# Performance work log

Measured on AMD Instinct MI355X. Metric: run time of the kernel, lower is better.

The kernel has to match this reference:

```python
"""Two-layer interleaved hybrid decoder trunk with Hymba-style meta tokens.

Input  x: (BATCH, SEQ, D_MODEL) float32.
Output:   (BATCH, SEQ, D_MODEL) float32, the residual stream after DEPTH layers
          with the meta-token positions removed.

Layer i uses token mixer (i mod 2): 0 = causal differential attention
(QK-norm + rotary), 1 = causal short gated depthwise convolution.
Every layer: h += mixer(rmsnorm(h)); h += swiglu(rmsnorm(h)).
"""
import math
import jax, jax.numpy as jnp
from jax import lax

D_MODEL = 1024
BATCH = 32
SEQ = 2048
DEPTH = 2

N_MIXERS = 2
N_META = 16
N_HEADS = 8
HEAD_DIM = 64
V_DIM = 2 * HEAD_DIM
QKV_DIM = 3 * N_HEADS * 2 * HEAD_DIM
ROPE_THETA = 10000.0
CONV_WIDTH = 3
D_FF = -(-8 * D_MODEL // (3 * 256)) * 256
Q_BLOCK = 128
EPS = 1e-6
N_ATTN_LAYERS = (DEPTH + 1) // 2
N_CONV_LAYERS = DEPTH // 2


def rms_norm(x, g):
    xf = x.astype(jnp.float32)
    y = xf * lax.rsqrt(jnp.mean(xf * xf, axis=-1, keepdims=True) + EPS)
    return (y * g.astype(jnp.float32)).astype(x.dtype)


def rope_tables(length):
    inv = 1.0 / (ROPE_THETA ** (jnp.arange(0, HEAD_DIM, 2, dtype=jnp.float32) / HEAD_DIM))
    pos = jnp.arange(length, dtype=jnp.float32)
    ang = pos[:, None] * inv[None, :]
    return jnp.cos(ang), jnp.sin(ang)


def apply_rope(x, cos, sin):
    xf = x.astype(jnp.float32)
    x1, x2 = jnp.split(xf, 2, axis=-1)
    out = jnp.concatenate([x1 * cos - x2 * sin, x2 * cos + x1 * sin], axis=-1)
    return out.astype(x.dtype)


def diff_attention(h, w_qkv, q_gain, k_gain, lam_q1, lam_k1, lam_q2, lam_k2,
                   sub_gain, w_o, lambda_init):
    b, length, _ = h.shape
    qkv = h @ w_qkv
    q, k, v = jnp.split(qkv, 3, axis=-1)
    q = q.reshape(b, length, N_HEADS, 2, HEAD_DIM).transpose(0, 2, 3, 1, 4)
    k = k.reshape(b, length, N_HEADS, 2, HEAD_DIM).transpose(0, 2, 3, 1, 4)
    v = v.reshape(b, length, N_HEADS, V_DIM).transpose(0, 2, 1, 3)
    cos, sin = rope_tables(length)
    q = apply_rope(rms_norm(q, q_gain), cos, sin) * (HEAD_DIM ** -0.5)
    k = apply_rope(rms_norm(k, k_gain), cos, sin)
    lam = (jnp.exp(jnp.sum(lam_q1.astype(jnp.float32) * lam_k1.astype(jnp.float32)))
           - jnp.exp(jnp.sum(lam_q2.astype(jnp.float32) * lam_k2.astype(jnp.float32)))
           + lambda_init)
    bounds = [(0, N_META)] + [(s, s + Q_BLOCK) for s in range(N_META, length, Q_BLOCK)]
    outs = []
    for qs, qe in bounds:
        qb = q[:, :, :, qs:qe]
        kb = k[:, :, :, :qe]
        vb = v[:, :, :qe]
        s = jnp.einsum('bhcqd,bhckd->bhcqk', qb, kb).astype(jnp.float32)
        mask = jnp.arange(qs, qe)[:, None] >= jnp.arange(qe)[None, :]
        s = jnp.where(mask, s, -jnp.inf)
        p = jax.nn.softmax(s, axis=-1)
        a = p[:, :, 0] - lam * p[:, :, 1]
        outs.append(jnp.einsum('bhqk,bhkd->bhqd', a.astype(vb.dtype), vb))
    o = jnp.concatenate(outs, axis=2)
    o = rms_norm(o, sub_gain) * (1.0 - lambda_init)
    o = o.transpose(0, 2, 1, 3).reshape(b, length, N_HEADS * V_DIM)
    return o @ w_o


def short_conv(h, w_in, conv_w, w_out):
    bcu = h @ w_in
    gate_b, gate_c, u = jnp.split(bcu, 3, axis=-1)
    z = gate_c * u
    zc = lax.conv_general_dilated(
        z, conv_w.astype(z.dtype), window_strides=(1,),
        padding=[(CONV_WIDTH - 1, 0)],
        dimension_numbers=('NWC', 'WIO', 'NWC'),
        feature_group_count=D_MODEL)
    return (gate_b * zc) @ w_out


def swiglu(h, w_gate_up, w_down):
    g, u = jnp.split(h @ w_gate_up, 2, axis=-1)
    return (jax.nn.silu(g) * u) @ w_down


def setup_inputs(seed: int = 0) -> dict:
    key = jax.random.key(seed)
    ks = jax.random.split(key, 20)
    f32 = jnp.float32
    nrm = lambda k, shape, scale: jax.random.normal(k, shape, f32) * scale
    gain = lambda k, shape: 1.0 + 0.02 * jax.random.normal(k, shape, f32)
    return {
        "x": nrm(ks[0], (BATCH, SEQ, D_MODEL), 1.0),
        "meta_tokens": nrm(ks[1], (N_META, D_MODEL), 1.0),
        "mixer_norm_g": gain(ks[2], (DEPTH, D_MODEL)),
        "ffn_norm_g": gain(ks[3], (DEPTH, D_MODEL)),
        "attn_w_qkv": nrm(ks[4], (N_ATTN_LAYERS, D_MODEL, QKV_DIM), D_MODEL ** -0.5),
        "attn_q_gain": gain(ks[5], (N_ATTN_LAYERS, HEAD_DIM)),
        "attn_k_gain": gain(ks[6], (N_ATTN_LAYERS, HEAD_DIM)),
        "attn_lambda_q1": nrm(ks[7], (N_ATTN_LAYERS, HEAD_DIM), 0.1),
        "attn_lambda_k1": nrm(ks[8], (N_ATTN_LAYERS, HEAD_DIM), 0.1),
        "attn_lambda_q2": nrm(ks[9], (N_ATTN_LAYERS, HEAD_DIM), 0.1),
        "attn_lambda_k2": nrm(ks[10], (N_ATTN_LAYERS, HEAD_DIM), 0.1),
        "attn_sub_gain": gain(ks[11], (N_ATTN_LAYERS, V_DIM)),
        "attn_w_o": nrm(ks[12], (N_ATTN_LAYERS, N_HEADS * V_DIM, D_MODEL), (N_HEADS * V_DIM) ** -0.5),
        "conv_w_in": nrm(ks[13], (N_CONV_LAYERS, D_MODEL, 3 * D_MODEL), D_MODEL ** -0.5),
        "conv_w": nrm(ks[14], (N_CONV_LAYERS, CONV_WIDTH, 1, D_MODEL), CONV_WIDTH ** -0.5),
        "conv_w_out": nrm(ks[15], (N_CONV_LAYERS, D_MODEL, D_MODEL), D_MODEL ** -0.5),
        "ffn_w_gate_up": nrm(ks[16], (DEPTH, D_MODEL, 2 * D_FF), D_MODEL ** -0.5),
        "ffn_w_down": nrm(ks[17], (DEPTH, D_FF, D_MODEL), D_FF ** -0.5),
    }


def reference(x, meta_tokens, mixer_norm_g, ffn_norm_g, attn_w_qkv, attn_q_gain,
              attn_k_gain, attn_lambda_q1, attn_lambda_k1, attn_lambda_q2,
              attn_lambda_k2, attn_sub_gain, attn_w_o, conv_w_in, conv_w,
              conv_w_out, ffn_w_gate_up, ffn_w_down):
    b = x.shape[0]
    meta = jnp.broadcast_to(meta_tokens.astype(x.dtype)[None], (b, N_META, D_MODEL))
    h = jnp.concatenate([meta, x], axis=1)
    for i in range(DEPTH):
        hn = rms_norm(h, mixer_norm_g[i])
        j = i // N_MIXERS
        if i % N_MIXERS == 0:
            lambda_init = 0.8 - 0.6 * math.exp(-0.3 * i)
            h = h + diff_attention(hn, attn_w_qkv[j], attn_q_gain[j], attn_k_gain[j],
                                   attn_lambda_q1[j], attn_lambda_k1[j],
                                   attn_lambda_q2[j], attn_lambda_k2[j],
                                   attn_sub_gain[j], attn_w_o[j], lambda_init)
        else:
            h = h + short_conv(hn, conv_w_in[j], conv_w[j], conv_w_out[j])
        h = h + swiglu(rms_norm(h, ffn_norm_g[i]), ffn_w_gate_up[i], ffn_w_down[i])
    return h[:, N_META:]
```

## Files before the change

kernel.hip:

```cpp
#include <hip/hip_runtime.h>
#include <hip/hip_cooperative_groups.h>
#include <cstdio>
#include <cstdint>
namespace cg = cooperative_groups;
namespace pg8 {
#define PG8_LAS __attribute__((address_space(3)))
typedef unsigned short bf16_t;
typedef short bf16x8 __attribute__((ext_vector_type(8)));
typedef float f32x4 __attribute__((ext_vector_type(4)));
typedef unsigned u32x4 __attribute__((ext_vector_type(4)));
constexpr int BM = 256, BK = 64, HALF = 128, HTB = HALF * BK * 2  , STAGE_BYTES = 8 * HTB, NXCD = 8, WGM = 8;

__host__ __device__ __forceinline__ int lds_byte(int r, int c) { const int st = (r >> 4) * 2 + (c >> 5), rr = r & 15, cc = c & 31, ob = rr * 64 + cc * 2; return st * 1024 + (ob ^ (((ob >> 9) & 1) << 5)); }
__host__ __device__ __forceinline__ void stage_rc(int b, int& R, int& C) { const int st = b / 1024, sb = b % 1024, swz = sb ^ (((sb >> 9) & 1) << 5); R = (st >> 1) * 16 + swz / 64; C = (st & 1) * 32 + (swz % 64) / 2; }
__host__ __device__ __forceinline__ int perm32(int rho) { const int n = rho >> 4, i = rho & 15; return 8 * (i >> 2) + 4 * n + (i & 3); }

struct Unit { int pm, pn; };
struct Gemm { const bf16_t* A; const bf16_t* Bt; int M, N, K; };

struct StaticOrder {
    int nM, nN, nwg, G, c;
    __host__ __device__ void init(int M, int N, int G_, int c_) { nM = M / BM; nN = N / BM; nwg = nM * nN; G = G_; c = c_; }
    __host__ __device__ bool next(int i, Unit& u) const {
        const long L = (long)i * G + c; if (L >= nwg) return false;
        int wgid = (int)L; { const int q = nwg / NXCD, r = nwg % NXCD, xcd = wgid % NXCD, off = wgid / NXCD; wgid = (xcd < r ? xcd * (q + 1) : r * (q + 1) + (xcd - r) * q) + off; }
        const int nig = WGM * nN, gid = wgid / nig, fm = gid * WGM, gsz = (nM - fm) < WGM ? (nM - fm) : WGM;
        u.pm = fm + ((wgid % nig) % gsz); u.pn = (wgid % nig) / gsz; return true;
    }
    __device__ __forceinline__ void a_ready(const Unit&) const {}
    __device__ __forceinline__ void done(const Unit&) const {}
};
__device__ __forceinline__ unsigned cvt_pk_bf16(float lo, float hi) { unsigned r; asm volatile("v_cvt_pk_bf16_f32 %0, %1, %2" : "=v"(r) : "v"(lo), "v"(hi)); return r; }
typedef unsigned u32x2 __attribute__((ext_vector_type(2)));
__device__ __forceinline__ int lane_id_v() { int l; asm volatile("v_mbcnt_lo_u32_b32 %0, -1, 0\n\tv_mbcnt_hi_u32_b32 %0, -1, %0" : "=v"(l)); return l; }
constexpr int LP_ = 2112, PADF_ = 48, LTOK_ = 2064;
constexpr float QSCALE_ = 0.125f * 1.4426950408889634f;
__device__ __forceinline__ float row_rstd(const float* ssp, int row) {
    const f32x4* p = (const f32x4*)(ssp + (size_t)row * 16);
    const f32x4 a = p[0], b = p[1], c = p[2], d = p[3];
    const float s = (((a[0] + a[1]) + (a[2] + a[3])) + ((b[0] + b[1]) + (b[2] + b[3]))) + (((c[0] + c[1]) + (c[2] + c[3])) + ((d[0] + d[1]) + (d[2] + d[3])));
    return rsqrtf(s * (1.0f / 1024.0f) + 1e-6f);
}
__device__ __forceinline__ u32x4 pack8(const f32x4 v0, const f32x4 v1) { u32x4 w; w.x = cvt_pk_bf16(v0[0], v0[1]); w.y = cvt_pk_bf16(v0[2], v0[3]); w.z = cvt_pk_bf16(v1[0], v1[1]); w.w = cvt_pk_bf16(v1[2], v1[3]); return w; }

struct EpiQKV {
    static constexpr bool PERM = true, AFTER_DRAIN = false;
    bf16_t* QKV; const float* ssp; const float* rope; const float* qg; const float* kg;
    __device__ __forceinline__ void operator()(const f32x4 (&acc)[2][2][4][2], const Unit& u, int wr, int wc, int fr, int fq) const {
        const int row0 = u.pm * BM + wr * 64 + fr, pn = u.pn;
        const int colbase = pn * 256 + wc * 64 + 8 * fq;
        if (pn < 8) {
            const float* gp = (pn < 4) ? qg : kg; const float osc = (pn < 4) ? QSCALE_ : 1.0f;
            f32x4 g[2][2];
#pragma unroll
            for (int bj = 0; bj < 2; ++bj)
#pragma unroll
                for (int n = 0; n < 2; ++n) g[bj][n] = *(const f32x4*)(gp + 32 * bj + 8 * fq + 4 * n);
#pragma unroll
            for (int ai = 0; ai < 2; ++ai)
#pragma unroll
                for (int m = 0; m < 4; ++m) {
                    const int row = row0 + ai * HALF + m * 16; const float rs = row_rstd(ssp, row);
                    f32x4 v[2][2]; float ss = 0.f;
#pragma unroll
                    for (int bj = 0; bj < 2; ++bj)
#pragma unroll
                        for (int n = 0; n < 2; ++n) { v[bj][n] = acc[ai][bj][m][n] * rs; const f32x4 x = v[bj][n]; ss += (x[0] * x[0] + x[1] * x[1]) + (x[2] * x[2] + x[3] * x[3]); }
                    ss += __shfl_xor(ss, 16); ss += __shfl_xor(ss, 32);
                    const float rn = rsqrtf(ss * (1.0f / 64.0f) + 1e-6f);
#pragma unroll
                    for (int bj = 0; bj < 2; ++bj)
#pragma unroll
                        for (int n = 0; n < 2; ++n) v[bj][n] = v[bj][n] * rn * g[bj][n];
                    int pos = (row % LP_) - PADF_; pos = pos < 0 ? 0 : pos;
                    const f32x4* rp = (const f32x4*)(rope + ((size_t)pos * 32 + 8 * fq) * 2);
                    f32x4 o1[2], o2[2];
#pragma unroll
                    for (int n = 0; n < 2; ++n) { const f32x4 ca = rp[2 * n], cb = rp[2 * n + 1];
                        const f32x4 x1 = v[0][n], x2 = v[1][n];
                        o1[n][0] = (x1[0] * ca[0] - x2[0] * ca[1]) * osc; o2[n][0] = (x2[0] * ca[0] + x1[0] * ca[1]) * osc;
                        o1[n][1] = (x1[1] * ca[2] - x2[1] * ca[3]) * osc; o2[n][1] = (x2[1] * ca[2] + x1[1] * ca[3]) * osc;
                        o1[n][2] = (x1[2] * cb[0] - x2[2] * cb[1]) * osc; o2[n][2] = (x2[2] * cb[0] + x1[2] * cb[1]) * osc;
                        o1[n][3] = (x1[3] * cb[2] - x2[3] * cb[3]) * osc; o2[n][3] = (x2[3] * cb[2] + x1[3] * cb[3]) * osc; }
                    bf16_t* rowp = QKV + (size_t)row * 3072 + colbase;
                    *(u32x4*)(rowp) = pack8(o1[0], o1[1]); *(u32x4*)(rowp + 32) = pack8(o2[0], o2[1]);
                }
        } else {
#pragma unroll
            for (int ai = 0; ai < 2; ++ai)
#pragma unroll
                for (int m = 0; m < 4; ++m) {
                    const int row = row0 + ai * HALF + m * 16; const float rs = row_rstd(ssp, row);
                    bf16_t* rowp = QKV + (size_t)row * 3072 + colbase;
#pragma unroll
                    for (int bj = 0; bj < 2; ++bj) *(u32x4*)(rowp + 32 * bj) = pack8(acc[ai][bj][m][0] * rs, acc[ai][bj][m][1] * rs);
                }
        }
    }
};
struct EpiGateUp {
    static constexpr bool PERM = true, AFTER_DRAIN = false;
    bf16_t* HID; const float* ssp;
    __device__ __forceinline__ void operator()(const f32x4 (&acc)[2][2][4][2], const Unit& u, int wr, int wc, int fr, int fq) const {
        const int row0 = u.pm * BM + wr * 64 + fr; const int col = u.pn * 128 + wc * 32 + 8 * fq;
#pragma unroll
        for (int ai = 0; ai < 2; ++ai)
#pragma unroll
            for (int m = 0; m < 4; ++m) {
                const int row = row0 + ai * HALF + m * 16; const float rs = row_rstd(ssp, row);
                f32x4 hv[2];
#pragma unroll
                for (int n = 0; n < 2; ++n) { const f32x4 g = acc[ai][0][m][n] * rs, uu = acc[ai][1][m][n] * rs;
#pragma unroll
                    for (int e = 0; e < 4; ++e) { const float sg = __builtin_amdgcn_rcpf(1.0f + __expf(-g[e])); hv[n][e] = g[e] * sg * uu[e]; } }
                *(u32x4*)(HID + (size_t)row * 2816 + col) = pack8(hv[0], hv[1]);
            }
    }
};
struct EpiWin {
    static constexpr bool PERM = true, AFTER_DRAIN = false;
    bf16_t* Z; bf16_t* GB; const float* ssp;
    __device__ __forceinline__ void operator()(const f32x4 (&acc)[2][2][4][2], const Unit& u, int wr, int wc, int fr, int fq) const {
        const int row0 = u.pm * BM + wr * 64 + fr, pn = u.pn;
#pragma unroll
        for (int ai = 0; ai < 2; ++ai)
#pragma unroll
            for (int m = 0; m < 4; ++m) {
                const int row = row0 + ai * HALF + m * 16; const float rs = row_rstd(ssp, row);
                if (pn < 8) {
                    const float rs2 = rs * rs;
                    *(u32x4*)(Z + (size_t)row * 1024 + pn * 128 + wc * 32 + 8 * fq) = pack8(acc[ai][0][m][0] * acc[ai][1][m][0] * rs2, acc[ai][0][m][1] * acc[ai][1][m][1] * rs2);
                } else {
                    bf16_t* rowp = GB + (size_t)row * 1024 + (pn - 8) * 256 + wc * 32 + 8 * fq;
#pragma unroll
                    for (int bj = 0; bj < 2; ++bj) *(u32x4*)(rowp + 128 * bj) = pack8(acc[ai][bj][m][0] * rs, acc[ai][bj][m][1] * rs);
                }
            }
    }
};
template <bool FINAL> struct EpiRes {
    static constexpr bool PERM = true, AFTER_DRAIN = false;
    float* H; bf16_t* XB; float* ssp; float* out;
    __device__ __forceinline__ void operator()(const f32x4 (&acc)[2][2][4][2], const Unit& u, int wr, int wc, int fr, int fq) const {
        const int row0 = u.pm * BM + wr * 64 + fr; const int c0 = u.pn * 256 + wc * 32 + 8 * fq;
#pragma unroll
        for (int ai = 0; ai < 2; ++ai)
#pragma unroll
            for (int m = 0; m < 4; ++m) {
                const int row = row0 + ai * HALF + m * 16; float ss = 0.f;
                const float* hp = H + (size_t)row * 1024 + c0;
                f32x4 nv[2][2];
#pragma unroll
                for (int bj = 0; bj < 2; ++bj) { nv[bj][0] = *(const f32x4*)(hp + 128 * bj) + acc[ai][bj][m][0]; nv[bj][1] = *(const f32x4*)(hp + 128 * bj + 4) + acc[ai][bj][m][1]; }
                if (!FINAL) {
#pragma unroll
                    for (int bj = 0; bj < 2; ++bj) {
                        *(f32x4*)(H + (size_t)row * 1024 + c0 + 128 * bj) = nv[bj][0]; *(f32x4*)(H + (size_t)row * 1024 + c0 + 128 * bj + 4) = nv[bj][1];
                        *(u32x4*)(XB + (size_t)row * 1024 + c0 + 128 * bj) = pack8(nv[bj][0], nv[bj][1]);
#pragma unroll
                        for (int n = 0; n < 2; ++n) { const f32x4 x = nv[bj][n]; ss += (x[0] * x[0] + x[1] * x[1]) + (x[2] * x[2] + x[3] * x[3]); }
                    }
                    ss += __shfl_xor(ss, 16); ss += __shfl_xor(ss, 32);
                    if (fq == 0) ssp[(size_t)row * 16 + 4 * u.pn + wc] = ss;
                } else {
                    const int b = row / LP_, p = row - b * LP_;
                    if (p >= 64) { float* op = out + ((size_t)b * 2048 + (p - 64)) * 1024 + c0;
#pragma unroll
                        for (int bj = 0; bj < 2; ++bj) { *(f32x4*)(op + 128 * bj) = nv[bj][0]; *(f32x4*)(op + 128 * bj + 4) = nv[bj][1]; } }
                }
            }
    }
};
template <class Epi, class Sched, bool ALIGN_EPI = false, bool SP2 = false>
__device__ __forceinline__ void gemm_phase(PG8_LAS unsigned char* lds, const Gemm g, const Sched& S, const Epi& E, const int wid) {
    const int lane = lane_id_v(), tid = wid * 64 + lane, wr = wid >> 2, wc = wid & 3, fr = lane & 15, fq = lane >> 4;
    const int K = g.K, nt = K / BK;
    unsigned voffA[2], voffB[2];
#pragma unroll
    for (int i = 0; i < 2; ++i) { int R, C; stage_rc(tid * 16 + i * 8192, R, C); const int Rb = Epi::PERM ? ((R & ~31) + perm32(R & 31)) : R;
        voffA[i] = (unsigned)(R * K + C) * 2u; voffB[i] = (unsigned)(Rb * K + C) * 2u; }
    const size_t kstep = (size_t)(BK * 2);
    const size_t hstep = (size_t)HALF * K * 2;
    const size_t tstep = 2 * hstep;
    const unsigned ldsw = (unsigned)wid * 1024u;
    const int aoff = lds_byte(wr * 64 + fr, fq * 8), boff = lds_byte(wc * 32 + fr, fq * 8);
#define PG8_SA(b, h) (((b) * 2 + (h)) * HTB)
#define PG8_SB(b, h) ((4 + (b) * 2 + (h)) * HTB)
#define PG8_STAGE(bufoff, gbase, voff) do { _Pragma("unroll") for (int _i = 0; _i < 2; ++_i) \
        __builtin_amdgcn_global_load_lds((const unsigned*)((const char*)(gbase) + (voff)[_i]), (PG8_LAS unsigned*)(lds + (bufoff) + ldsw + _i * 8192), 16, 0, 0); } while (0)
#define PG8_LDA(dst, b, h) do { _Pragma("unroll") for (int m = 0; m < 4; ++m) _Pragma("unroll") for (int k = 0; k < 2; ++k) dst[m][k] = *(const PG8_LAS bf16x8*)(lds + PG8_SA(b, h) + aoff + m * 2048 + k * 1024); } while (0)
#define PG8_LDB(dst, b, h) do { _Pragma("unroll") for (int n = 0; n < 2; ++n) _Pragma("unroll") for (int k = 0; k < 2; ++k) dst[n][k] = *(const PG8_LAS bf16x8*)(lds + PG8_SB(b, h) + boff + n * 2048 + k * 1024); } while (0)
#define PG8_MMA(ai, bj, At, Bt) do { __builtin_amdgcn_s_setprio(1); _Pragma("unroll") for (int m = 0; m < 4; ++m) _Pragma("unroll") for (int n = 0; n < 2; ++n) _Pragma("unroll") for (int k = 0; k < 2; ++k) \
        acc[ai][bj][m][n] = __builtin_amdgcn_mfma_f32_16x16x32_bf16(Bt[n][k], At[m][k], acc[ai][bj][m][n], 0, 0, 0); __builtin_amdgcn_s_setprio(0); } while (0)
#define PG8_WAIT_V(n) asm volatile("s_waitcnt vmcnt(" #n ")" ::: "memory")
#define PG8_WAIT_L(n) asm volatile("s_waitcnt lgkmcnt(" #n ")" ::: "memory")
#define PG8_BAR __builtin_amdgcn_s_barrier()
#define PG8_SCHED __builtin_amdgcn_sched_barrier(0)
    Unit cur, nxt; int ui = 0;
    if (!S.next(0, cur)) return;
    f32x4 acc[2][2][4][2];
#pragma unroll
    for (int a = 0; a < 2; ++a)
#pragma unroll
        for (int b = 0; b < 2; ++b)
#pragma unroll
            for (int m = 0; m < 4; ++m)
#pragma unroll
                for (int n = 0; n < 2; ++n) acc[a][b][m][n] = (f32x4){0.f, 0.f, 0.f, 0.f};
    bf16x8 At[4][2], B0[2][2], B1[2][2];
    const char* cA = (const char*)g.A + (size_t)cur.pm * tstep; const char* cB = (const char*)g.Bt + (size_t)cur.pn * tstep;
    S.a_ready(cur);
    if constexpr (SP2) {
        PG8_STAGE(PG8_SB(0, 0), cB, voffB); PG8_STAGE(PG8_SB(0, 1), cB + hstep, voffB); PG8_STAGE(PG8_SA(0, 0), cA, voffA); PG8_STAGE(PG8_SA(0, 1), cA + hstep, voffA);
        if (wr == 1) PG8_BAR;
        PG8_WAIT_V(2); PG8_BAR;
        PG8_STAGE(PG8_SB(1, 0), cB + kstep, voffB); PG8_STAGE(PG8_SA(1, 0), cA + kstep, voffA); PG8_STAGE(PG8_SB(1, 1), cB + hstep + kstep, voffB);
        PG8_WAIT_V(6); PG8_BAR;
    } else {
        PG8_STAGE(PG8_SB(0, 0), cB, voffB); PG8_STAGE(PG8_SA(0, 0), cA, voffA); PG8_STAGE(PG8_SB(0, 1), cB + hstep, voffB); PG8_STAGE(PG8_SA(0, 1), cA + hstep, voffA);
        if (wr == 1) PG8_BAR;
        PG8_WAIT_V(4); PG8_BAR;
        PG8_STAGE(PG8_SB(1, 0), cB + kstep, voffB); PG8_STAGE(PG8_SA(1, 0), cA + kstep, voffA); PG8_STAGE(PG8_SB(1, 1), cB + hstep + kstep, voffB);
        PG8_WAIT_V(6); PG8_BAR;
    }
    for (;;) {
        const bool has_next = S.next(ui + 1, nxt);
        const char* nA = has_next ? (const char*)g.A + (size_t)nxt.pm * tstep : cA; const char* nB = has_next ? (const char*)g.Bt + (size_t)nxt.pn * tstep : cB;
        for (int t = 0; t < nt; t += 2) {
            const bool last = (t == nt - 2);
            const char* a1 = cA + (size_t)(t + 1) * kstep;
            const char* a2 = last ? nA : cA + (size_t)(t + 2) * kstep; const char* b2 = last ? nB : cB + (size_t)(t + 2) * kstep;
            const char* a3 = a2 + kstep; const char* b3 = b2 + kstep;
            if (last && has_next) S.a_ready(nxt);
            if constexpr (SP2) {
            PG8_LDB(B0, 0, 0); PG8_LDB(B1, 0, 1); PG8_SCHED; PG8_LDA(At, 0, 0); PG8_STAGE(PG8_SA(1, 1), a1 + hstep, voffA);
            PG8_WAIT_V(8); PG8_WAIT_L(0); PG8_BAR; PG8_MMA(0, 0, At, B0); PG8_MMA(0, 1, At, B1); PG8_BAR; PG8_SCHED;
            PG8_LDA(At, 0, 1); PG8_STAGE(PG8_SB(0, 0), b2, voffB); PG8_STAGE(PG8_SB(0, 1), b2 + hstep, voffB); PG8_STAGE(PG8_SA(0, 0), a2, voffA);
            PG8_WAIT_V(8); PG8_WAIT_L(0); PG8_BAR; PG8_MMA(1, 0, At, B0); PG8_MMA(1, 1, At, B1); PG8_BAR; PG8_SCHED;
            PG8_LDB(B0, 1, 0); PG8_LDB(B1, 1, 1); PG8_SCHED; PG8_LDA(At, 1, 0); PG8_STAGE(PG8_SA(0, 1), a2 + hstep, voffA);
            PG8_WAIT_V(8); PG8_WAIT_L(0); PG8_BAR; PG8_MMA(0, 0, At, B0); PG8_MMA(0, 1, At, B1); PG8_BAR; PG8_SCHED;
            PG8_LDA(At, 1, 1); PG8_STAGE(PG8_SB(1, 0), b3, voffB); PG8_STAGE(PG8_SB(1, 1), b3 + hstep, voffB); PG8_STAGE(PG8_SA(1, 0), a3, voffA);
            PG8_WAIT_V(8); PG8_WAIT_L(0); PG8_BAR; PG8_MMA(1, 0, At, B0); PG8_MMA(1, 1, At, B1); PG8_BAR; PG8_SCHED;
            } else {
            PG8_LDB(B0, 0, 0); PG8_SCHED; PG8_LDA(At, 0, 0); PG8_STAGE(PG8_SA(1, 1), a1 + hstep, voffA);
            PG8_WAIT_L(8); PG8_BAR; PG8_WAIT_L(0); PG8_MMA(0, 0, At, B0); PG8_BAR; PG8_SCHED;
            PG8_LDB(B1, 0, 1); PG8_STAGE(PG8_SB(0, 0), b2, voffB);
            PG8_BAR; PG8_WAIT_L(0); PG8_MMA(0, 1, At, B1); PG8_BAR;
            PG8_LDA(At, 0, 1); PG8_STAGE(PG8_SA(0, 0), a2, voffA);
            PG8_BAR; PG8_WAIT_L(0); PG8_MMA(1, 0, At, B0); PG8_BAR; PG8_SCHED;
            PG8_STAGE(PG8_SB(0, 1), b2 + hstep, voffB);
            PG8_WAIT_V(6); PG8_BAR; PG8_MMA(1, 1, At, B1); PG8_BAR;
            PG8_LDB(B0, 1, 0); PG8_SCHED; PG8_LDA(At, 1, 0); PG8_STAGE(PG8_SA(0, 1), a2 + hstep, voffA);
            PG8_WAIT_L(8); PG8_BAR; PG8_WAIT_L(0); PG8_MMA(0, 0, At, B0); PG8_BAR; PG8_SCHED;
            PG8_LDB(B1, 1, 1); PG8_STAGE(PG8_SB(1, 0), b3, voffB);
            PG8_BAR; PG8_WAIT_L(0); PG8_MMA(0, 1, At, B1); PG8_BAR;
            PG8_LDA(At, 1, 1); PG8_STAGE(PG8_SA(1, 0), a3, voffA);
            PG8_BAR; PG8_WAIT_L(0); PG8_MMA(1, 0, At, B0); PG8_BAR; PG8_SCHED;
            PG8_STAGE(PG8_SB(1, 1), b3 + hstep, voffB);
            PG8_WAIT_V(6); PG8_BAR; PG8_MMA(1, 1, At, B1); PG8_BAR;
            }
        }
        if constexpr (ALIGN_EPI) { if (wr == 0) PG8_BAR; }
        if constexpr (!Epi::AFTER_DRAIN) { E(acc, cur, wr, wc, fr, fq); S.done(cur); }
        if (!has_next) break;
#pragma unroll
        for (int a = 0; a < 2; ++a)
#pragma unroll
            for (int b = 0; b < 2; ++b)
#pragma unroll
                for (int m = 0; m < 4; ++m)
#pragma unroll
                    for (int n = 0; n < 2; ++n) acc[a][b][m][n] = (f32x4){0.f, 0.f, 0.f, 0.f};
        cur = nxt; cA = nA; cB = nB; ++ui;
        if constexpr (ALIGN_EPI) { if (wr == 1) PG8_BAR; }
    }
    PG8_WAIT_V(0);
    if constexpr (!ALIGN_EPI) { if (wr == 0) PG8_BAR; }
    PG8_BAR;
    if constexpr (Epi::AFTER_DRAIN) { E.fused(acc, cur, wr, wc, fr, fq, lds, wid, lane); S.done(cur); }
#undef PG8_SA
#undef PG8_SB
#undef PG8_STAGE
#undef PG8_LDA
#undef PG8_LDB
#undef PG8_MMA
#undef PG8_WAIT_V
#undef PG8_WAIT_L
#undef PG8_BAR
#undef PG8_SCHED
}
}
namespace att {
#define LAS __attribute__((address_space(3)))
typedef unsigned short bf16_t;
typedef short bf16x8 __attribute__((ext_vector_type(8)));
typedef short s16x4 __attribute__((ext_vector_type(4)));
typedef float f32x16 __attribute__((ext_vector_type(16)));
typedef float f32x4 __attribute__((ext_vector_type(4)));
typedef unsigned u32x4 __attribute__((ext_vector_type(4)));
constexpr int LP = 2112, PADF = 48, PITCH = 3072;
constexpr int KV_BUF = 32768, V_OFF = 16384, OST_OFF = 65536, OST_PITCH = 272, OST_WAVE = 32 * OST_PITCH, WSF_OFF = OST_OFF + 8 * OST_WAVE, ATT_LDS = WSF_OFF + 8 * 256;
__device__ __forceinline__ int crow(int r, int hi) { return (r & 3) + 8 * (r >> 2) + 4 * hi; }
__device__ __forceinline__ unsigned cvtpk(float lo, float hi) { unsigned r; asm volatile("v_cvt_pk_bf16_f32 %0, %1, %2" : "=v"(r) : "v"(lo), "v"(hi)); return r; }
__device__ __forceinline__ s16x4 vtr(const LAS unsigned char* p) { return __builtin_bit_cast(s16x4, __builtin_amdgcn_ds_read_tr16_b64_v4i16((LAS s16x4*)p)); }

__device__ __forceinline__ void stage_tile(LAS unsigned char* lds, int bufoff, const bf16_t* QKV, long rowbase, int h, int t, int wid, int lane) {
#pragma unroll
    for (int i = 0; i < 2; ++i) {
        const int ci = 2 * wid + i;
        const bf16_t* ks = QKV + (size_t)(rowbase + 64 * t + lane) * PITCH + 1024 + h * 128 + ci * 8;
        __builtin_amdgcn_global_load_lds((const unsigned*)ks, (LAS unsigned*)(lds + bufoff + ci * 1024), 16, 0, 0);
    }
#pragma unroll
    for (int i = 0; i < 2; ++i) {
        const int pi = 2 * wid + i, db = pi >> 2, kg = pi & 3;
        const bf16_t* vs = QKV + (size_t)(rowbase + 64 * t + 16 * kg + (lane >> 2)) * PITCH + 2048 + h * 128 + db * 32 + (lane & 3) * 8;
        __builtin_amdgcn_global_load_lds((const unsigned*)vs, (LAS unsigned*)(lds + bufoff + V_OFF + pi * 1024), 16, 0, 0);
    }
}

__device__ __forceinline__ void attn_unit(LAS unsigned char* lds, const bf16_t* QKV, bf16_t* O, int b, int h, int q0, int nqw, float lam, const float* subg, const int wid) {
    const int lane = pg8::lane_id_v(), r32 = lane & 31, hi = lane >> 5;
    const long rowbase = (long)b * LP;
    const int NT = (q0 + 32 * nqw) >> 6;
    const bool active = wid < nqw;
    const int qabs = q0 + 32 * wid + r32, qfirst = q0 + 32 * wid, qlast = qfirst + 31;
    LAS unsigned char* qw = lds + OST_OFF + wid * OST_WAVE + lane * 16;
    {
        const bf16_t* qp = QKV + (size_t)(rowbase + (active ? qabs : 0)) * PITCH + h * 128 + hi * 8;
#pragma unroll
        for (int j = 0; j < 8; ++j) *(LAS bf16x8*)(qw + j * 1024) = *(const bf16x8*)(qp + (j >> 2) * 64 + (j & 3) * 16);
    }
    f32x16 o[2][4];
#pragma unroll
    for (int c = 0; c < 2; ++c)
#pragma unroll
        for (int db = 0; db < 4; ++db)
#pragma unroll
            for (int r = 0; r < 16; ++r) o[c][db][r] = 0.f;
    float lsum[2] = {0.f, 0.f};
    stage_tile(lds, 0, QKV, rowbase, h, 0, wid, lane);
    for (int t = 0; t < NT; ++t) {
        __syncthreads();
        const int buf = (t & 1) * KV_BUF;
        if (t + 1 < NT) stage_tile(lds, ((t + 1) & 1) * KV_BUF, QKV, rowbase, h, t + 1, wid, lane);
        if (active && 64 * t <= qlast) {
            const bool needmask = (t == 0) || (64 * t + 63 > qfirst);
            const LAS unsigned char* kb = lds + buf + hi * 1024 + r32 * 16;
            const LAS unsigned char* vp = lds + buf + V_OFF + ((lane >> 4) & 1) * 32 + (lane & 3) * 8 + (4 * hi + ((lane & 15) >> 2)) * 64;
            int mhi = qabs - 64 * t - 4 * hi, mlo = PADF - 64 * t - 4 * hi;
            asm volatile("" : "+v"(mhi), "+v"(mlo));
#pragma unroll
            for (int c = 0; c < 2; ++c) {
                f32x16 p0, p1;
#pragma unroll
                for (int r = 0; r < 16; ++r) { p0[r] = 0.f; p1[r] = 0.f; }
#pragma unroll
                for (int d0 = 0; d0 < 4; ++d0) {
                    const bf16x8 k0 = *(const LAS bf16x8*)(kb + (c * 8 + 2 * d0) * 1024);
                    const bf16x8 k1 = *(const LAS bf16x8*)(kb + (c * 8 + 2 * d0) * 1024 + 512);
                    const bf16x8 qv = *(const LAS bf16x8*)(qw + (c * 4 + d0) * 1024);
                    p0 = __builtin_amdgcn_mfma_f32_32x32x16_bf16(k0, qv, p0, 0, 0, 0);
                    p1 = __builtin_amdgcn_mfma_f32_32x32x16_bf16(k1, qv, p1, 0, 0, 0);
                    if (d0 == 1) __builtin_amdgcn_sched_barrier(0);
                }
#pragma unroll
                for (int r = 0; r < 16; ++r) { p0[r] = __builtin_amdgcn_exp2f(p0[r]); p1[r] = __builtin_amdgcn_exp2f(p1[r]); }
                if (needmask) {
#pragma unroll
                    for (int r = 0; r < 16; ++r) { const int cr = (r & 3) + 8 * (r >> 2);
                        if (cr > mhi) p0[r] = 0.f;
                        if (cr + 32 > mhi) p1[r] = 0.f; }
                    if (t == 0) {
#pragma unroll
                        for (int r = 0; r < 16; ++r) { const int cr = (r & 3) + 8 * (r >> 2);
                            if (cr < mlo) p0[r] = 0.f;
                            if (cr + 32 < mlo) p1[r] = 0.f; }
                    }
                }
                float s = 0.f;
#pragma unroll
                for (int r = 0; r < 16; ++r) s += p0[r] + p1[r];
                lsum[c] += s;
                u32x4 pw[4];
                pw[0] = (u32x4){cvtpk(p0[0], p0[1]), cvtpk(p0[2], p0[3]), cvtpk(p0[4], p0[5]), cvtpk(p0[6], p0[7])};
                pw[1] = (u32x4){cvtpk(p0[8], p0[9]), cvtpk(p0[10], p0[11]), cvtpk(p0[12], p0[13]), cvtpk(p0[14], p0[15])};
                pw[2] = (u32x4){cvtpk(p1[0], p1[1]), cvtpk(p1[2], p1[3]), cvtpk(p1[4], p1[5]), cvtpk(p1[6], p1[7])};
                pw[3] = (u32x4){cvtpk(p1[8], p1[9]), cvtpk(p1[10], p1[11]), cvtpk(p1[12], p1[13]), cvtpk(p1[14], p1[15])};
                __builtin_amdgcn_sched_barrier(0);
#pragma unroll
                for (int db = 0; db < 4; ++db) {
#pragma unroll
                    for (int ks = 0; ks < 4; ++ks) {
                        const s16x4 lo = vtr(vp + db * 4096 + ks * 1024), hh = vtr(vp + db * 4096 + ks * 1024 + 512);
                        const bf16x8 vf = (bf16x8){lo[0], lo[1], lo[2], lo[3], hh[0], hh[1], hh[2], hh[3]};
                        o[c][db] = __builtin_amdgcn_mfma_f32_32x32x16_bf16(__builtin_bit_cast(bf16x8, pw[ks]), vf, o[c][db], 0, 0, 0);
                    }
                    __builtin_amdgcn_sched_barrier(0);
                }
            }
        }
    }
    if (active) {
        float l0 = lsum[0], l1 = lsum[1];
        l0 += __shfl_xor(l0, 32); l1 += __shfl_xor(l1, 32);
        LAS float* wsf = (LAS float*)(lds + WSF_OFF) + wid * 64;
        if (hi == 0) { wsf[r32] = l0; wsf[32 + r32] = l1; }
        asm volatile("s_waitcnt lgkmcnt(0)" ::: "memory");
#pragma unroll
        for (int r = 0; r < 16; ++r) { const float a0 = wsf[crow(r, hi)], a1 = wsf[32 + crow(r, hi)];
            const float rl0 = a0 > 0.f ? 1.0f / a0 : 0.f, rl1 = a1 > 0.f ? lam / a1 : 0.f; float s = 0.f;
#pragma unroll
            for (int db = 0; db < 4; ++db) { const float v = o[0][db][r] * rl0 - o[1][db][r] * rl1; o[0][db][r] = v; s += v * v; }
            s += __shfl_xor(s, 1); s += __shfl_xor(s, 2); s += __shfl_xor(s, 4); s += __shfl_xor(s, 8); s += __shfl_xor(s, 16);
            const float rn = rsqrtf(s * (1.0f / 128.0f) + 1e-6f) * 0.8f;
#pragma unroll
            for (int db = 0; db < 4; ++db) o[0][db][r] *= rn; }
        LAS unsigned short* stg = (LAS unsigned short*)(lds + OST_OFF + wid * OST_WAVE);
#pragma unroll
        for (int db = 0; db < 4; ++db) { const float sg = subg[db * 32 + r32];
#pragma unroll
            for (int r = 0; r < 16; ++r) { const unsigned w = cvtpk(o[0][db][r] * sg, 0.f); stg[crow(r, hi) * (OST_PITCH / 2) + db * 32 + r32] = (unsigned short)(w & 0xffffu); } }
        asm volatile("s_waitcnt lgkmcnt(0)" ::: "memory");
        int lsel = lane; asm volatile("" : "+v"(lsel));
        bf16_t* Ow = O + (size_t)(rowbase + qfirst + (lsel >> 4)) * 1024 + h * 128 + (lsel & 15) * 8;
        const LAS unsigned char* sp = (const LAS unsigned char*)stg + (lsel >> 4) * OST_PITCH + (lsel & 15) * 16;
#pragma unroll
        for (int it = 0; it < 8; ++it) { const u32x4 v = *(const LAS u32x4*)(sp + it * 4 * OST_PITCH); *(u32x4*)Ow = v; Ow += 4 * 1024; asm volatile("" : "+v"(Ow)); }
    }
    __syncthreads();
}
}
typedef unsigned short bf16;
typedef unsigned v4u __attribute__((ext_vector_type(4)));
typedef float f32x4 __attribute__((ext_vector_type(4)));
constexpr int NWAVES = 8;
#ifndef MK_PER_PHASE
#define MK_PER_PHASE 0
#endif
constexpr int NPHASE = 11;
constexpr int D = 1024, NB = 32, SEQ = 2048, LTOK = 2064, PADF = 48, LP = 2112, MP = NB * LP;
constexpr int NQKV = 3072, DFF = 2816, NGU = 5632;
constexpr size_t al256(size_t x) { return (x + 255) & ~(size_t)255; }
constexpr size_t WS_WQKV = 0;
constexpr size_t WS_WO   = WS_WQKV + (size_t)NQKV * D * 2;
constexpr size_t WS_WGU0 = WS_WO + (size_t)D * D * 2;
constexpr size_t WS_WD0  = WS_WGU0 + (size_t)NGU * D * 2;
constexpr size_t WS_WIN  = WS_WD0 + (size_t)D * DFF * 2;
constexpr size_t WS_WOUT = WS_WIN + (size_t)NQKV * D * 2;
constexpr size_t WS_WGU1 = WS_WOUT + (size_t)D * D * 2;
constexpr size_t WS_WD1  = WS_WGU1 + (size_t)NGU * D * 2;
constexpr size_t WS_ROPE = WS_WD1 + (size_t)D * DFF * 2;
constexpr size_t WS_SSP  = WS_ROPE + al256((size_t)LTOK * 32 * 2 * 4);
constexpr size_t WS_H    = WS_SSP + (size_t)MP * 16 * 4;
constexpr size_t WS_XB   = WS_H + (size_t)MP * D * 4;
constexpr size_t WS_BIG  = WS_XB + (size_t)MP * D * 2;
constexpr size_t WS_O    = WS_BIG + (size_t)MP * NQKV * 2;
constexpr size_t WS_CTL  = WS_O + (size_t)MP * D * 2;
constexpr size_t CTL_BYTES = 16384;
constexpr size_t WS_END  = WS_CTL + CTL_BYTES;
constexpr int LDS_BYTES = 147456;
static_assert(att::ATT_LDS <= LDS_BYTES && pg8::STAGE_BYTES <= LDS_BYTES, "LDS map");

__device__ __forceinline__ unsigned f2bf(float f) { unsigned u = __builtin_bit_cast(unsigned, f); return (u + 0x7fffu + ((u >> 16) & 1u)) >> 16; }
__device__ __forceinline__ unsigned pk2(float lo, float hi) { return f2bf(lo) | (f2bf(hi) << 16); }
__device__ __forceinline__ float wave_sum(float v) {
#pragma unroll
    for (int o = 1; o < 64; o <<= 1) v += __shfl_xor(v, o);
    return v;
}
__device__ __forceinline__ float wave_max(float v) {
#pragma unroll
    for (int o = 1; o < 64; o <<= 1) v = fmaxf(v, __shfl_xor(v, o));
    return v;
}
__device__ __forceinline__ int col_perm(int mode, int n) {
    if (mode == 1) return (n & ~255) + 128 * ((n >> 5) & 1) + 32 * ((n >> 6) & 3) + (n & 31);
    if (mode == 2) { const int up = n >= DFF ? 1 : 0, j = n - up * DFF; return 256 * (j >> 7) + 128 * up + (j & 127); }
    if (mode == 3) { if (n < 1024) return 2048 + n; const int up = n >= 2048 ? 1 : 0, j = (n - 1024) & 1023; return 256 * (j >> 7) + 128 * up + (j & 127); }
    return n;
}
__device__ __forceinline__ void transpose_item(const float* W, int K, int N, bf16* WT, const float* gain, int mode, LAS float* scr, int item, int lane) {
    const int nblk = N / 32, kb = item / nblk, nb = item % nblk, k0 = 64 * kb, n0 = 32 * nb;
#pragma unroll 8
    for (int i = 0; i < 32; ++i) { const int kk = 2 * i + (lane >> 5); scr[kk * 33 + (lane & 31)] = W[(size_t)(k0 + kk) * N + n0 + (lane & 31)]; }
    asm volatile("s_waitcnt lgkmcnt(0)" ::: "memory");
    const int c = lane & 7;
    float gv[8];
#pragma unroll
    for (int e = 0; e < 8; ++e) gv[e] = gain ? gain[k0 + 8 * c + e] : 1.0f;
#pragma unroll
    for (int j = 0; j < 4; ++j) { const int n = (lane >> 3) + 8 * j; const LAS float* s = scr + (8 * c) * 33 + n;
        v4u o; o.x = pk2(s[0 * 33] * gv[0], s[1 * 33] * gv[1]); o.y = pk2(s[2 * 33] * gv[2], s[3 * 33] * gv[3]); o.z = pk2(s[4 * 33] * gv[4], s[5 * 33] * gv[5]); o.w = pk2(s[6 * 33] * gv[6], s[7 * 33] * gv[7]);
        *(v4u*)(WT + (size_t)col_perm(mode, n0 + n) * K + k0 + 8 * c) = o; }
    asm volatile("s_waitcnt lgkmcnt(0)" ::: "memory");
}
__device__ __forceinline__ void sincos_acc(float angf, float& c, float& s) {
    const double TWO_PI = 6.283185307179586476925286766559;
    double a = (double)angf; const double n = rint(a / TWO_PI); double r = a - n * TWO_PI;
    const double r2 = r * r; double cs = 1.0, sn = r, tc = 1.0, ts = r;
#pragma unroll 1
    for (int k = 1; k <= 14; ++k) { tc = -tc * r2 / (double)((2 * k - 1) * (2 * k)); ts = -ts * r2 / (double)((2 * k) * (2 * k + 1)); cs += tc; sn += ts; }
    c = (float)cs; s = (float)sn;
}

#define XB_TMO      128
#define XB_XCNT(j)  (256  + 64 * (j))
#define XB_XSUB(j)  (1280 + 64 * (j))
#define XB_XGEN(j)  (2304 + 64 * (j))
#define XB_TOP      3328
#define XB_TOPGEN   3392
#define XCD_BAR_WORDS 3456
#define XB_SPIN_CAP (1u << 18)

__device__ __forceinline__ unsigned xb_ld(unsigned* p)              { return __hip_atomic_load(p, __ATOMIC_RELAXED, __HIP_MEMORY_SCOPE_AGENT); }
__device__ __forceinline__ unsigned xb_add(unsigned* p, unsigned v) { return __hip_atomic_fetch_add(p, v, __ATOMIC_RELAXED, __HIP_MEMORY_SCOPE_AGENT); }
__device__ __forceinline__ unsigned xb_xcc_id() { return (unsigned)__builtin_amdgcn_s_getreg((3 << 11) | 20) & 0xFu; }
#define XB_SPIN(cond, bar) do { unsigned _sp = 0; while (cond) { __builtin_amdgcn_s_sleep(1); \
    if ((++_sp & 255u) == 0u) { if (xb_ld(&(bar)[XB_TMO])) break; if (_sp > XB_SPIN_CAP) { atomicAdd(&(bar)[XB_TMO], 1u); break; } } } } while (0)

struct XcdBarrier {
    unsigned* bar; unsigned x;
    volatile LAS unsigned* st;
};

__device__ __forceinline__ XcdBarrier xcd_barrier_post(unsigned* bar, volatile LAS unsigned* st) {
    XcdBarrier b; b.bar = bar; b.x = xb_xcc_id(); b.st = st;
    if (threadIdx.x == 0) (void)xb_add(&bar[XB_XCNT(b.x)], 1u);
    return b;
}
__device__ __forceinline__ void xcd_barrier_complete(unsigned* bar, unsigned x, unsigned& nloc, unsigned& nx) {
    const unsigned G = gridDim.x * gridDim.y * gridDim.z;
    unsigned sum, cnt, mine, sp = 0u;
    for (;;) {
        sum = 0u; cnt = 0u; mine = 0u;
#pragma unroll
        for (unsigned j = 0; j < 16; ++j) { const unsigned c = xb_ld(&bar[XB_XCNT(j)]); sum += c; cnt += (c > 0u) ? 1u : 0u; mine = (j == x) ? c : mine; }
        if (sum == G) break;
        __builtin_amdgcn_s_sleep(1);
        if ((++sp & 255u) == 0u) { if (xb_ld(&bar[XB_TMO])) break; if (sp > XB_SPIN_CAP) { atomicAdd(&bar[XB_TMO], 1u); break; } }
    }
    nloc = mine > 0u ? mine : 1u; nx = cnt > 0u ? cnt : 1u;
}

__device__ __forceinline__ void xcd_barrier(const XcdBarrier& b) {
    asm volatile("s_waitcnt vmcnt(0)" ::: "memory");
    __syncthreads();
    if (threadIdx.x == 0) {
        unsigned* bar = b.bar;
        __builtin_amdgcn_s_waitcnt(0);
        unsigned nloc = b.st[0], nx = b.st[1];
        if (nloc == 0u) { xcd_barrier_complete(bar, b.x, nloc, nx); b.st[0] = nloc; b.st[1] = nx; }
        const unsigned old = xb_add(&bar[XB_XSUB(b.x)], 1u);
        const unsigned gen = old / nloc;
        if (old + 1u == (gen + 1u) * nloc) {
            __builtin_amdgcn_fence(__ATOMIC_RELEASE, "agent");
            asm volatile("s_waitcnt vmcnt(0)" ::: "memory");
            const unsigned og = xb_add(&bar[XB_TOP], 1u);
            const unsigned tg = og / nx;
            if (og + 1u == (tg + 1u) * nx) xb_add(&bar[XB_TOPGEN], 1u);
            else XB_SPIN(xb_ld(&bar[XB_TOPGEN]) == tg, bar);
            __builtin_amdgcn_fence(__ATOMIC_ACQUIRE, "agent");
            xb_add(&bar[XB_XGEN(b.x)], 1u);
            asm volatile("s_waitcnt vmcnt(0)" ::: "memory");
        } else {
            XB_SPIN(xb_ld(&bar[XB_XGEN(b.x)]) == gen, bar);
            __builtin_amdgcn_fence(__ATOMIC_ACQUIRE, "agent");
            asm volatile("s_waitcnt vmcnt(0)" ::: "memory");
        }
    }
    __syncthreads();
}

constexpr int MISC_OFF = LDS_BYTES - 64;
struct Args { const float* in[18]; float* out; unsigned char* ws; int ph_lo, ph_hi; };

__device__ __forceinline__ void prologue(const Args& a, LAS unsigned char* lds, int wave, int lane, int gw, int NGW) {
    unsigned char* ws = a.ws;
    LAS float* scr = (LAS float*)(lds + wave * 16384);
    const float* mix_g = a.in[2]; const float* ffn_g = a.in[3];
    constexpr int I_QKV = (D / 64) * (NQKV / 32), I_O = (D / 64) * (D / 32), I_GU = (D / 64) * (NGU / 32), I_DN = (DFF / 64) * (D / 32);
    constexpr int NITEMS = 2 * I_QKV + 2 * I_O + 2 * I_GU + 2 * I_DN;
    for (int it = gw; it < NITEMS; it += NGW) {
        int r = it;
        if (r < I_QKV) { transpose_item(a.in[4], D, NQKV, (bf16*)(ws + WS_WQKV), mix_g, 1, scr, r, lane); continue; } r -= I_QKV;
        if (r < I_O)   { transpose_item(a.in[12], D, D, (bf16*)(ws + WS_WO), nullptr, 0, scr, r, lane); continue; } r -= I_O;
        if (r < I_GU)  { transpose_item(a.in[16], D, NGU, (bf16*)(ws + WS_WGU0), ffn_g, 2, scr, r, lane); continue; } r -= I_GU;
        if (r < I_DN)  { transpose_item(a.in[17], DFF, D, (bf16*)(ws + WS_WD0), nullptr, 0, scr, r, lane); continue; } r -= I_DN;
        if (r < I_QKV) { transpose_item(a.in[13], D, NQKV, (bf16*)(ws + WS_WIN), mix_g + D, 3, scr, r, lane); continue; } r -= I_QKV;
        if (r < I_O)   { transpose_item(a.in[15], D, D, (bf16*)(ws + WS_WOUT), nullptr, 0, scr, r, lane); continue; } r -= I_O;
        if (r < I_GU)  { transpose_item(a.in[16] + (size_t)D * NGU, D, NGU, (bf16*)(ws + WS_WGU1), ffn_g + D, 2, scr, r, lane); continue; } r -= I_GU;
        transpose_item(a.in[17] + (size_t)DFF * D, DFF, D, (bf16*)(ws + WS_WD1), nullptr, 0, scr, r, lane);
    }
    { float* rope = (float*)(ws + WS_ROPE);
      for (int e = gw * 64 + lane; e < LTOK * 32; e += NGW * 64) { const int pos = e >> 5, i = e & 31;
          const float inv = (float)exp(-9.210340371976184 * (double)(2 * i) / 64.0);
          const float ang = (float)pos * inv; float c, s; sincos_acc(ang, c, s); rope[2 * e] = c; rope[2 * e + 1] = s; } }
    { const float* x = a.in[0]; const float* meta = a.in[1]; float* H = (float*)(ws + WS_H); bf16* XB = (bf16*)(ws + WS_XB); float* ssp = (float*)(ws + WS_SSP);
      for (int m = gw; m < MP; m += NGW) { const int b = m / LP, p = m - b * LP;
          const float* src = p < PADF ? nullptr : (p < 64 ? meta + (size_t)(p - PADF) * D : x + ((size_t)b * SEQ + (p - 64)) * D);
          f32x4 v[4]; float s = 0.f;
#pragma unroll
          for (int j = 0; j < 4; ++j) { v[j] = src ? *((const f32x4*)src + 64 * j + lane) : (f32x4){0.f, 0.f, 0.f, 0.f}; s += (v[j][0] * v[j][0] + v[j][1] * v[j][1]) + (v[j][2] * v[j][2] + v[j][3] * v[j][3]); }
          s = wave_sum(s);
#pragma unroll
          for (int j = 0; j < 4; ++j) { *((f32x4*)(H + (size_t)m * D) + 64 * j + lane) = v[j];
              *((unsigned long long*)(XB + (size_t)m * D) + 64 * j + lane) = (unsigned long long)pk2(v[j][0], v[j][1]) | ((unsigned long long)pk2(v[j][2], v[j][3]) << 32); }
          if (lane < 16) ssp[(size_t)m * 16 + lane] = lane == 0 ? s : 0.f; } }
}
__device__ __forceinline__ void conv_phase(const Args& a, int lane, int gw, int NGW) {
    const bf16* Z = (const bf16*)(a.ws + WS_BIG); const bf16* GB = Z + (size_t)MP * D; bf16* Y = (bf16*)(a.ws + WS_O); const float* cw = a.in[14];
    for (int it = gw; it < (MP / 16) * 2; it += NGW) {
        const int rb = it >> 1, col = (it & 1) * 512 + lane * 8, row0 = rb * 16, p0 = row0 % LP;
        float w0[8], w1[8], w2[8], zm2[8], zm1[8];
#pragma unroll
        for (int e = 0; e < 8; ++e) { w0[e] = cw[col + e]; w1[e] = cw[D + col + e]; w2[e] = cw[2 * D + col + e]; zm2[e] = 0.f; zm1[e] = 0.f; }
        if (p0 != 0) { const v4u a2 = *(const v4u*)(Z + (size_t)(row0 - 2) * D + col), a1 = *(const v4u*)(Z + (size_t)(row0 - 1) * D + col);
#pragma unroll
            for (int e = 0; e < 4; ++e) { zm2[2 * e] = __uint_as_float(a2[e] << 16); zm2[2 * e + 1] = __uint_as_float(a2[e] & 0xffff0000u); zm1[2 * e] = __uint_as_float(a1[e] << 16); zm1[2 * e + 1] = __uint_as_float(a1[e] & 0xffff0000u); } }
#pragma unroll 4
        for (int i = 0; i < 16; ++i) { const size_t off = (size_t)(row0 + i) * D + col; const v4u zz = *(const v4u*)(Z + off), gg = *(const v4u*)(GB + off);
            float z[8], g[8], y[8];
#pragma unroll
            for (int e = 0; e < 4; ++e) { z[2 * e] = __uint_as_float(zz[e] << 16); z[2 * e + 1] = __uint_as_float(zz[e] & 0xffff0000u); g[2 * e] = __uint_as_float(gg[e] << 16); g[2 * e + 1] = __uint_as_float(gg[e] & 0xffff0000u); }
#pragma unroll
            for (int e = 0; e < 8; ++e) { y[e] = g[e] * (w0[e] * zm2[e] + w1[e] * zm1[e] + w2[e] * z[e]); zm2[e] = zm1[e]; zm1[e] = z[e]; }
            v4u o; o.x = pk2(y[0], y[1]); o.y = pk2(y[2], y[3]); o.z = pk2(y[4], y[5]); o.w = pk2(y[6], y[7]);
            *(v4u*)(Y + off) = o; }
    }
}

__global__ void __launch_bounds__(NWAVES * 64, 2) mega_fwd(Args args) {
    extern __shared__ __attribute__((aligned(16))) unsigned char lds_raw[];
    LAS unsigned char* lds = (LAS unsigned char*)lds_raw;
    cg::grid_group grid = cg::this_grid();
    const int wave = __builtin_amdgcn_readfirstlane(threadIdx.x >> 6);
    const int G = gridDim.x, gw = blockIdx.x * NWAVES + wave, NGW = G * NWAVES;
    unsigned char* ws = args.ws;
    float* H = (float*)(ws + WS_H); bf16* XB = (bf16*)(ws + WS_XB); float* SSP = (float*)(ws + WS_SSP); bf16* BIG = (bf16*)(ws + WS_BIG); bf16* OB = (bf16*)(ws + WS_O);
    const int lo = args.ph_lo, hi = args.ph_hi;
    if (threadIdx.x < 16) ((LAS unsigned*)(lds + MISC_OFF))[threadIdx.x] = 0u;
    __syncthreads();
    XcdBarrier bar = xcd_barrier_post((unsigned*)(ws + WS_CTL), (volatile LAS unsigned*)(lds + MISC_OFF));
#ifndef PHASE_MASK
#define PHASE_MASK 0x7ff
#endif
#define IN(k) (((PHASE_MASK >> (k)) & 1) && lo <= (k) && (k) < hi)
#define SEAM(k) do { if (IN(k) && IN((k) + 1)) { if ((k) == 0) grid.sync(); else xcd_barrier(bar); } } while (0)
    if (IN(0)) { prologue(args, lds, wave, pg8::lane_id_v(), gw, NGW); }
    SEAM(0);
    if (IN(1)) {
        pg8::Gemm g{XB, (const bf16*)(ws + WS_WQKV), MP, NQKV, D}; pg8::StaticOrder S; S.init(MP, NQKV, G, (int)blockIdx.x);
        pg8::EpiQKV E{BIG, SSP, (const float*)(ws + WS_ROPE), args.in[5], args.in[6]};
        pg8::gemm_phase<pg8::EpiQKV, pg8::StaticOrder, true, true>(lds, g, S, E, wave);
    }
    SEAM(1);
    if (IN(2)) {
        const int lane = pg8::lane_id_v();
        float s1 = wave_sum(args.in[7][lane] * args.in[8][lane]), s2 = wave_sum(args.in[9][lane] * args.in[10][lane]);
        const float lam = expf(s1) - expf(s2) + 0.2f;
        for (int bh = blockIdx.x; bh < NB * 8; bh += G) { const int b = bh >> 3, h = bh & 7;
#pragma unroll 1
            for (int j = -1; j < 8; ++j) att::attn_unit(lds, BIG, OB, b, h, j < 0 ? 0 : 64 + 256 * j, j < 0 ? 2 : 8, lam, args.in[11], wave); }
    }
    SEAM(2);
    if (IN(3)) {
        pg8::Gemm g{OB, (const bf16*)(ws + WS_WO), MP, D, D}; pg8::StaticOrder S; S.init(MP, D, G, (int)blockIdx.x);
        pg8::EpiRes<false> E{H, XB, SSP, nullptr};
        pg8::gemm_phase<pg8::EpiRes<false>, pg8::StaticOrder, true, true>(lds, g, S, E, wave);
    }
    SEAM(3);
    if (IN(4)) {
        pg8::Gemm g{XB, (const bf16*)(ws + WS_WGU0), MP, NGU, D}; pg8::StaticOrder S; S.init(MP, NGU, G, (int)blockIdx.x);
        pg8::EpiGateUp E{BIG, SSP};
        pg8::gemm_phase<pg8::EpiGateUp, pg8::StaticOrder, true, true>(lds, g, S, E, wave);
    }
    SEAM(4);
    if (IN(5)) {
        pg8::Gemm g{BIG, (const bf16*)(ws + WS_WD0), MP, D, DFF}; pg8::StaticOrder S; S.init(MP, D, G, (int)blockIdx.x);
        pg8::EpiRes<false> E{H, XB, SSP, nullptr};
        pg8::gemm_phase<pg8::EpiRes<false>, pg8::StaticOrder, true, true>(lds, g, S, E, wave);
    }
    SEAM(5);
    if (IN(6)) {
        pg8::Gemm g{XB, (const bf16*)(ws + WS_WIN), MP, NQKV, D}; pg8::StaticOrder S; S.init(MP, NQKV, G, (int)blockIdx.x);
        pg8::EpiWin E{BIG, BIG + (size_t)MP * D, SSP};
        pg8::gemm_phase<pg8::EpiWin, pg8::StaticOrder, true, true>(lds, g, S, E, wave);
    }
    SEAM(6);
    if (IN(7)) { conv_phase(args, pg8::lane_id_v(), gw, NGW); }
    SEAM(7);
    if (IN(8)) {
        pg8::Gemm g{OB, (const bf16*)(ws + WS_WOUT), MP, D, D}; pg8::StaticOrder S; S.init(MP, D, G, (int)blockIdx.x);
        pg8::EpiRes<false> E{H, XB, SSP, nullptr};
        pg8::gemm_phase<pg8::EpiRes<false>, pg8::StaticOrder, true, true>(lds, g, S, E, wave);
    }
    SEAM(8);
    if (IN(9)) {
        pg8::Gemm g{XB, (const bf16*)(ws + WS_WGU1), MP, NGU, D}; pg8::StaticOrder S; S.init(MP, NGU, G, (int)blockIdx.x);
        pg8::EpiGateUp E{BIG, SSP};
        pg8::gemm_phase<pg8::EpiGateUp, pg8::StaticOrder, true, true>(lds, g, S, E, wave);
    }
    SEAM(9);
    if (IN(10)) {
        pg8::Gemm g{BIG, (const bf16*)(ws + WS_WD1), MP, D, DFF}; pg8::StaticOrder S; S.init(MP, D, G, (int)blockIdx.x);
        pg8::EpiRes<true> E{H, nullptr, nullptr, args.out};
        pg8::gemm_phase<pg8::EpiRes<true>, pg8::StaticOrder, true, true>(lds, g, S, E, wave);
    }
#undef IN
#undef SEAM
}

extern "C" void kernel_launch(void* const* d_in, const int* in_sizes, int n_in, void* d_out, int out_size, void* d_ws, size_t ws_size, hipStream_t stream) {
    static int grid = 0;
    if (grid == 0) {
        if (n_in != 18 || ws_size < WS_END) { fprintf(stderr, "kernel_launch: need 18 inputs and %zu bytes of workspace (got %d, %zu)\n", (size_t)WS_END, n_in, ws_size); grid = -1; return; }
        int dev = 0, cus = 0, per_cu = 0;
        hipGetDevice(&dev); hipDeviceGetAttribute(&cus, hipDeviceAttributeMultiprocessorCount, dev);
        if (hipFuncSetAttribute((const void*)mega_fwd, hipFuncAttributeMaxDynamicSharedMemorySize, LDS_BYTES) != hipSuccess) { fprintf(stderr, "kernel_launch: hipFuncSetAttribute failed\n"); grid = -1; return; }
        if (hipOccupancyMaxActiveBlocksPerMultiprocessor(&per_cu, (const void*)mega_fwd, NWAVES * 64, LDS_BYTES) != hipSuccess || per_cu < 1) { fprintf(stderr, "kernel_launch: occupancy query says %d\n", per_cu); per_cu = 1; }
        (void)hipGetLastError();
        grid = cus * per_cu;
    }
    if (grid < 0) return;
    Args a{};
    for (int i = 0; i < 18; ++i) a.in[i] = (const float*)d_in[i];
    a.out = (float*)d_out; a.ws = (unsigned char*)d_ws;
#if MK_PER_PHASE
    for (int p = 0; p < NPHASE; ++p) { a.ph_lo = p; a.ph_hi = p + 1; hipLaunchKernelGGL(mega_fwd, dim3(grid), dim3(NWAVES * 64), LDS_BYTES, stream, a); }
#else
    a.ph_lo = 0; a.ph_hi = NPHASE;
    if (hipMemsetAsync((char*)d_ws + WS_CTL, 0, CTL_BYTES, stream) != hipSuccess) { fprintf(stderr, "kernel_launch: memset failed\n"); return; }
    void* kargs[] = {&a};
    hipError_t e = hipLaunchCooperativeKernel((const void*)mega_fwd, dim3(grid), dim3(NWAVES * 64), kargs, LDS_BYTES, stream);
    if (e != hipSuccess) fprintf(stderr, "kernel_launch: cooperative launch failed: %s (grid %d)\n", hipGetErrorString(e), grid);
#endif
}
```

Before: 4.805 ms.

## Factor shared meta-token rows out of per-batch GEMMs into skinny side computations

The meta tokens are identical across the batch and, being causal, depend only on themselves. This change computes their path once with small skinny GEMMs and scalar epilogues in new phases. The main token GEMMs then shrink from 2112 padded rows per batch element to 2048, with attention and conv reading precomputed meta K/V and conv history from the workspace. In exchange it adds extra phases and grid barriers plus a single-block serial meta computation, and it adds a PROBE_DUP debug hook.

```diff
diff --git a/kernel.hip b/kernel.hip
--- a/kernel.hip
+++ b/kernel.hip
@@ -33,7 +33,7 @@
 __device__ __forceinline__ unsigned cvt_pk_bf16(float lo, float hi) { unsigned r; asm volatile("v_cvt_pk_bf16_f32 %0, %1, %2" : "=v"(r) : "v"(lo), "v"(hi)); return r; }
 typedef unsigned u32x2 __attribute__((ext_vector_type(2)));
 __device__ __forceinline__ int lane_id_v() { int l; asm volatile("v_mbcnt_lo_u32_b32 %0, -1, 0\n\tv_mbcnt_hi_u32_b32 %0, -1, %0" : "=v"(l)); return l; }
-constexpr int LP_ = 2112, PADF_ = 48, LTOK_ = 2064;
+constexpr int LP_ = 2048, NMETA_ = 16;
 constexpr float QSCALE_ = 0.125f * 1.4426950408889634f;
 __device__ __forceinline__ float row_rstd(const float* ssp, int row) {
     const f32x4* p = (const f32x4*)(ssp + (size_t)row * 16);
@@ -72,7 +72,7 @@
                     for (int bj = 0; bj < 2; ++bj)
 #pragma unroll
                         for (int n = 0; n < 2; ++n) v[bj][n] = v[bj][n] * rn * g[bj][n];
-                    int pos = (row % LP_) - PADF_; pos = pos < 0 ? 0 : pos;
+                    const int pos = (row % LP_) + NMETA_;
                     const f32x4* rp = (const f32x4*)(rope + ((size_t)pos * 32 + 8 * fq) * 2);
                     f32x4 o1[2], o2[2];
 #pragma unroll
@@ -140,7 +140,7 @@
 };
 template <bool FINAL> struct EpiRes {
     static constexpr bool PERM = true, AFTER_DRAIN = false;
-    float* H; bf16_t* XB; float* ssp; float* out;
+    const float* base; float* H; bf16_t* XB; float* ssp; float* out;
     __device__ __forceinline__ void operator()(const f32x4 (&acc)[2][2][4][2], const Unit& u, int wr, int wc, int fr, int fq) const {
         const int row0 = u.pm * BM + wr * 64 + fr; const int c0 = u.pn * 256 + wc * 32 + 8 * fq;
 #pragma unroll
@@ -148,7 +148,7 @@
 #pragma unroll
             for (int m = 0; m < 4; ++m) {
                 const int row = row0 + ai * HALF + m * 16; float ss = 0.f;
-                const float* hp = H + (size_t)row * 1024 + c0;
+                const float* hp = base + (size_t)row * 1024 + c0;
                 f32x4 nv[2][2];
 #pragma unroll
                 for (int bj = 0; bj < 2; ++bj) { nv[bj][0] = *(const f32x4*)(hp + 128 * bj) + acc[ai][bj][m][0]; nv[bj][1] = *(const f32x4*)(hp + 128 * bj + 4) + acc[ai][bj][m][1]; }
@@ -163,10 +163,9 @@
                     ss += __shfl_xor(ss, 16); ss += __shfl_xor(ss, 32);
                     if (fq == 0) ssp[(size_t)row * 16 + 4 * u.pn + wc] = ss;
                 } else {
-                    const int b = row / LP_, p = row - b * LP_;
-                    if (p >= 64) { float* op = out + ((size_t)b * 2048 + (p - 64)) * 1024 + c0;
-#pragma unroll
-                        for (int bj = 0; bj < 2; ++bj) { *(f32x4*)(op + 128 * bj) = nv[bj][0]; *(f32x4*)(op + 128 * bj + 4) = nv[bj][1]; } }
+                    float* op = out + (size_t)row * 1024 + c0;
+#pragma unroll
+                    for (int bj = 0; bj < 2; ++bj) { *(f32x4*)(op + 128 * bj) = nv[bj][0]; *(f32x4*)(op + 128 * bj + 4) = nv[bj][1]; }
                 }
             }
     }
@@ -298,28 +297,29 @@
 typedef float f32x16 __attribute__((ext_vector_type(16)));
 typedef float f32x4 __attribute__((ext_vector_type(4)));
 typedef unsigned u32x4 __attribute__((ext_vector_type(4)));
-constexpr int LP = 2112, PADF = 48, PITCH = 3072;
+constexpr int LP = 2048, PADF = 48, PITCH = 3072;
 constexpr int KV_BUF = 32768, V_OFF = 16384, OST_OFF = 65536, OST_PITCH = 272, OST_WAVE = 32 * OST_PITCH, WSF_OFF = OST_OFF + 8 * OST_WAVE, ATT_LDS = WSF_OFF + 8 * 256;
 __device__ __forceinline__ int crow(int r, int hi) { return (r & 3) + 8 * (r >> 2) + 4 * hi; }
 __device__ __forceinline__ unsigned cvtpk(float lo, float hi) { unsigned r; asm volatile("v_cvt_pk_bf16_f32 %0, %1, %2" : "=v"(r) : "v"(lo), "v"(hi)); return r; }
 __device__ __forceinline__ s16x4 vtr(const LAS unsigned char* p) { return __builtin_bit_cast(s16x4, __builtin_amdgcn_ds_read_tr16_b64_v4i16((LAS s16x4*)p)); }
 
-__device__ __forceinline__ void stage_tile(LAS unsigned char* lds, int bufoff, const bf16_t* QKV, long rowbase, int h, int t, int wid, int lane) {
+__device__ __forceinline__ void stage_tile(LAS unsigned char* lds, int bufoff, const bf16_t* QKV, const bf16_t* MQKV, long rowbase, int h, int t, int wid, int lane) {
+    const bf16_t* src = (t == 0) ? MQKV : QKV + (size_t)(rowbase + 64 * (t - 1)) * PITCH;
 #pragma unroll
     for (int i = 0; i < 2; ++i) {
         const int ci = 2 * wid + i;
-        const bf16_t* ks = QKV + (size_t)(rowbase + 64 * t + lane) * PITCH + 1024 + h * 128 + ci * 8;
+        const bf16_t* ks = src + (size_t)lane * PITCH + 1024 + h * 128 + ci * 8;
         __builtin_amdgcn_global_load_lds((const unsigned*)ks, (LAS unsigned*)(lds + bufoff + ci * 1024), 16, 0, 0);
     }
 #pragma unroll
     for (int i = 0; i < 2; ++i) {
         const int pi = 2 * wid + i, db = pi >> 2, kg = pi & 3;
-        const bf16_t* vs = QKV + (size_t)(rowbase + 64 * t + 16 * kg + (lane >> 2)) * PITCH + 2048 + h * 128 + db * 32 + (lane & 3) * 8;
+        const bf16_t* vs = src + (size_t)(16 * kg + (lane >> 2)) * PITCH + 2048 + h * 128 + db * 32 + (lane & 3) * 8;
         __builtin_amdgcn_global_load_lds((const unsigned*)vs, (LAS unsigned*)(lds + bufoff + V_OFF + pi * 1024), 16, 0, 0);
     }
 }
 
-__device__ __forceinline__ void attn_unit(LAS unsigned char* lds, const bf16_t* QKV, bf16_t* O, int b, int h, int q0, int nqw, float lam, const float* subg, const int wid) {
+__device__ __forceinline__ void attn_unit(LAS unsigned char* lds, const bf16_t* QKV, const bf16_t* MQKV, bf16_t* O, int b, int h, int q0, int nqw, float lam, const float* subg, const int wid) {
     const int lane = pg8::lane_id_v(), r32 = lane & 31, hi = lane >> 5;
     const long rowbase = (long)b * LP;
     const int NT = (q0 + 32 * nqw) >> 6;
@@ -327,7 +327,7 @@
     const int qabs = q0 + 32 * wid + r32, qfirst = q0 + 32 * wid, qlast = qfirst + 31;
     LAS unsigned char* qw = lds + OST_OFF + wid * OST_WAVE + lane * 16;
     {
-        const bf16_t* qp = QKV + (size_t)(rowbase + (active ? qabs : 0)) * PITCH + h * 128 + hi * 8;
+        const bf16_t* qp = QKV + (size_t)(rowbase + (active ? qabs - 64 : 0)) * PITCH + h * 128 + hi * 8;
 #pragma unroll
         for (int j = 0; j < 8; ++j) *(LAS bf16x8*)(qw + j * 1024) = *(const bf16x8*)(qp + (j >> 2) * 64 + (j & 3) * 16);
     }
@@ -339,11 +339,11 @@
 #pragma unroll
             for (int r = 0; r < 16; ++r) o[c][db][r] = 0.f;
     float lsum[2] = {0.f, 0.f};
-    stage_tile(lds, 0, QKV, rowbase, h, 0, wid, lane);
+    stage_tile(lds, 0, QKV, MQKV, rowbase, h, 0, wid, lane);
     for (int t = 0; t < NT; ++t) {
         __syncthreads();
         const int buf = (t & 1) * KV_BUF;
-        if (t + 1 < NT) stage_tile(lds, ((t + 1) & 1) * KV_BUF, QKV, rowbase, h, t + 1, wid, lane);
+        if (t + 1 < NT) stage_tile(lds, ((t + 1) & 1) * KV_BUF, QKV, MQKV, rowbase, h, t + 1, wid, lane);
         if (active && 64 * t <= qlast) {
             const bool needmask = (t == 0) || (64 * t + 63 > qfirst);
             const LAS unsigned char* kb = lds + buf + hi * 1024 + r32 * 16;
@@ -423,7 +423,7 @@
             for (int r = 0; r < 16; ++r) { const unsigned w = cvtpk(o[0][db][r] * sg, 0.f); stg[crow(r, hi) * (OST_PITCH / 2) + db * 32 + r32] = (unsigned short)(w & 0xffffu); } }
         asm volatile("s_waitcnt lgkmcnt(0)" ::: "memory");
         int lsel = lane; asm volatile("" : "+v"(lsel));
-        bf16_t* Ow = O + (size_t)(rowbase + qfirst + (lsel >> 4)) * 1024 + h * 128 + (lsel & 15) * 8;
+        bf16_t* Ow = O + (size_t)(rowbase + qfirst - 64 + (lsel >> 4)) * 1024 + h * 128 + (lsel & 15) * 8;
         const LAS unsigned char* sp = (const LAS unsigned char*)stg + (lsel >> 4) * OST_PITCH + (lsel & 15) * 16;
 #pragma unroll
         for (int it = 0; it < 8; ++it) { const u32x4 v = *(const LAS u32x4*)(sp + it * 4 * OST_PITCH); *(u32x4*)Ow = v; Ow += 4 * 1024; asm volatile("" : "+v"(Ow)); }
@@ -434,12 +434,17 @@
 typedef unsigned short bf16;
 typedef unsigned v4u __attribute__((ext_vector_type(4)));
 typedef float f32x4 __attribute__((ext_vector_type(4)));
+typedef short bf16x8 __attribute__((ext_vector_type(8)));
 constexpr int NWAVES = 8;
 #ifndef MK_PER_PHASE
 #define MK_PER_PHASE 0
 #endif
-constexpr int NPHASE = 11;
-constexpr int D = 1024, NB = 32, SEQ = 2048, LTOK = 2064, PADF = 48, LP = 2112, MP = NB * LP;
+constexpr int NPHASE = 13;
+#ifndef PROBE_DUP
+#define PROBE_DUP -1
+#endif
+#define REPS(k) for (int rep_ = 0; rep_ < ((PROBE_DUP) == (k) ? 2 : 1); ++rep_)
+constexpr int D = 1024, NB = 32, SEQ = 2048, LTOK = 2064, NMETA = 16, LP = 2048, MP = NB * LP;
 constexpr int NQKV = 3072, DFF = 2816, NGU = 5632;
 constexpr size_t al256(size_t x) { return (x + 255) & ~(size_t)255; }
 constexpr size_t WS_WQKV = 0;
@@ -456,7 +461,19 @@
 constexpr size_t WS_XB   = WS_H + (size_t)MP * D * 4;
 constexpr size_t WS_BIG  = WS_XB + (size_t)MP * D * 2;
 constexpr size_t WS_O    = WS_BIG + (size_t)MP * NQKV * 2;
-constexpr size_t WS_CTL  = WS_O + (size_t)MP * D * 2;
+constexpr size_t WS_MXB  = WS_O + (size_t)MP * D * 2;
+constexpr size_t WS_MRS  = WS_MXB + 16 * 1024 * 2;
+constexpr size_t WS_MC1  = WS_MRS + 256;
+constexpr size_t WS_MQKV = WS_MC1 + 16 * 3072 * 4;
+constexpr size_t WS_MOM  = WS_MQKV + 64 * 3072 * 2;
+constexpr size_t WS_MC2  = WS_MOM + 16 * 1024 * 2;
+constexpr size_t WS_MC3  = WS_MC2 + 16 * 1024 * 4;
+constexpr size_t WS_MH1  = WS_MC3 + 16 * 5632 * 4;
+constexpr size_t WS_MHID = WS_MH1 + 16 * 1024 * 4;
+constexpr size_t WS_MC4  = WS_MHID + 16 * 2816 * 2;
+constexpr size_t WS_MC5  = WS_MC4 + 16 * 1024 * 4;
+constexpr size_t WS_MZ   = WS_MC5 + 16 * 2048 * 4;
+constexpr size_t WS_CTL  = WS_MZ + 16 * 1024 * 2;
 constexpr size_t CTL_BYTES = 16384;
 constexpr size_t WS_END  = WS_CTL + CTL_BYTES;
 constexpr int LDS_BYTES = 147456;
@@ -596,17 +613,123 @@
       for (int e = gw * 64 + lane; e < LTOK * 32; e += NGW * 64) { const int pos = e >> 5, i = e & 31;
           const float inv = (float)exp(-9.210340371976184 * (double)(2 * i) / 64.0);
           const float ang = (float)pos * inv; float c, s; sincos_acc(ang, c, s); rope[2 * e] = c; rope[2 * e + 1] = s; } }
-    { const float* x = a.in[0]; const float* meta = a.in[1]; float* H = (float*)(ws + WS_H); bf16* XB = (bf16*)(ws + WS_XB); float* ssp = (float*)(ws + WS_SSP);
-      for (int m = gw; m < MP; m += NGW) { const int b = m / LP, p = m - b * LP;
-          const float* src = p < PADF ? nullptr : (p < 64 ? meta + (size_t)(p - PADF) * D : x + ((size_t)b * SEQ + (p - 64)) * D);
+    { const float* x = a.in[0]; bf16* XB = (bf16*)(ws + WS_XB); float* ssp = (float*)(ws + WS_SSP);
+      for (int m = gw; m < MP; m += NGW) {
+          const float* src = x + (size_t)m * D;
           f32x4 v[4]; float s = 0.f;
 #pragma unroll
-          for (int j = 0; j < 4; ++j) { v[j] = src ? *((const f32x4*)src + 64 * j + lane) : (f32x4){0.f, 0.f, 0.f, 0.f}; s += (v[j][0] * v[j][0] + v[j][1] * v[j][1]) + (v[j][2] * v[j][2] + v[j][3] * v[j][3]); }
+          for (int j = 0; j < 4; ++j) { v[j] = *((const f32x4*)src + 64 * j + lane); s += (v[j][0] * v[j][0] + v[j][1] * v[j][1]) + (v[j][2] * v[j][2] + v[j][3] * v[j][3]); }
           s = wave_sum(s);
 #pragma unroll
-          for (int j = 0; j < 4; ++j) { *((f32x4*)(H + (size_t)m * D) + 64 * j + lane) = v[j];
-              *((unsigned long long*)(XB + (size_t)m * D) + 64 * j + lane) = (unsigned long long)pk2(v[j][0], v[j][1]) | ((unsigned long long)pk2(v[j][2], v[j][3]) << 32); }
+          for (int j = 0; j < 4; ++j) *((unsigned long long*)(XB + (size_t)m * D) + 64 * j + lane) = (unsigned long long)pk2(v[j][0], v[j][1]) | ((unsigned long long)pk2(v[j][2], v[j][3]) << 32);
           if (lane < 16) ssp[(size_t)m * 16 + lane] = lane == 0 ? s : 0.f; } }
+    { const float* meta = a.in[1]; bf16* MXB = (bf16*)(ws + WS_MXB); float* mrs = (float*)(ws + WS_MRS);
+      if (gw < NMETA) { const int m = gw; const float* src = meta + (size_t)m * D; f32x4 v[4]; float s = 0.f;
+#pragma unroll
+          for (int j = 0; j < 4; ++j) { v[j] = *((const f32x4*)src + 64 * j + lane); s += (v[j][0] * v[j][0] + v[j][1] * v[j][1]) + (v[j][2] * v[j][2] + v[j][3] * v[j][3]); }
+          s = wave_sum(s);
+#pragma unroll
+          for (int j = 0; j < 4; ++j) *((unsigned long long*)(MXB + (size_t)m * D) + 64 * j + lane) = (unsigned long long)pk2(v[j][0], v[j][1]) | ((unsigned long long)pk2(v[j][2], v[j][3]) << 32);
+          if (lane == 0) mrs[m] = s; }
+      v4u* mz = (v4u*)(ws + WS_MQKV);
+      for (int e = gw * 64 + lane; e < 48 * 3072 * 2 / 16; e += NGW * 64) mz[e] = (v4u){0u, 0u, 0u, 0u}; }
+}
+template <int AMODE> __device__ __forceinline__ void skinny_gemm(const bf16* A, const float* P, const float* Q, int K, const bf16* Bt, int mode, int n_src0, int ntiles, float* C, int ldc, int gw, int NGW, int lane) {
+    const int fr = lane & 15, fq = lane >> 4;
+    for (int tile = gw; tile < ntiles; tile += NGW) {
+        const bf16* bp = Bt + (size_t)col_perm(mode, n_src0 + tile * 16 + fr) * K + 8 * fq;
+        f32x4 acc = {0.f, 0.f, 0.f, 0.f};
+#pragma unroll 4
+        for (int kk = 0; kk < K; kk += 32) {
+            bf16x8 av;
+            if (AMODE == 0) av = *(const bf16x8*)(A + (size_t)fr * K + kk + 8 * fq);
+            else { const float* pp = P + (size_t)fr * K + kk + 8 * fq; const float* qq = Q + (size_t)fr * K + kk + 8 * fq;
+                const f32x4 p0 = *(const f32x4*)pp, p1 = *(const f32x4*)(pp + 4), q0 = *(const f32x4*)qq, q1 = *(const f32x4*)(qq + 4);
+                v4u t; t.x = pk2(p0[0] + q0[0], p0[1] + q0[1]); t.y = pk2(p0[2] + q0[2], p0[3] + q0[3]); t.z = pk2(p1[0] + q1[0], p1[1] + q1[1]); t.w = pk2(p1[2] + q1[2], p1[3] + q1[3]);
+                av = __builtin_bit_cast(bf16x8, t); }
+            const bf16x8 bv = *(const bf16x8*)(bp + kk);
+            acc = __builtin_amdgcn_mfma_f32_16x16x32_bf16(av, bv, acc, 0, 0, 0);
+        }
+#pragma unroll
+        for (int j = 0; j < 4; ++j) C[(size_t)(4 * fq + j) * ldc + tile * 16 + fr] = acc[j];
+    }
+}
+__device__ __forceinline__ void meta_e1(const Args& a, LAS unsigned char* lds, int wave, int lane) {
+    unsigned char* ws = a.ws;
+    const float* C1 = (const float*)(ws + WS_MC1); const float* mrs = (const float*)(ws + WS_MRS); const float* rope = (const float*)(ws + WS_ROPE);
+    bf16* MQ = (bf16*)(ws + WS_MQKV); bf16* OM = (bf16*)(ws + WS_MOM);
+    const float* qg = a.in[5]; const float* kg = a.in[6]; const float* subg = a.in[11];
+    const float lam = expf(wave_sum(a.in[7][lane] * a.in[8][lane])) - expf(wave_sum(a.in[9][lane] * a.in[10][lane])) + 0.2f;
+    LAS float* kl = (LAS float*)(lds + wave * 16384);
+    LAS float* vl = kl + 2048;
+    const int h = wave, i = lane & 31;
+#pragma unroll 1
+    for (int r = 0; r < 16; ++r) {
+        const float rs = rsqrtf(mrs[r] * (1.0f / 1024.0f) + 1e-6f);
+        const float cs = rope[(r * 32 + i) * 2], sn = rope[(r * 32 + i) * 2 + 1];
+#pragma unroll
+        for (int c = 0; c < 2; ++c) {
+            float x = C1[(size_t)r * 3072 + 1024 + h * 128 + c * 64 + lane] * rs;
+            const float ss = wave_sum(x * x); x = x * rsqrtf(ss * (1.0f / 64.0f) + 1e-6f) * kg[lane];
+            const float pr = __shfl_xor(x, 32); const float o = lane < 32 ? x * cs - pr * sn : x * cs + pr * sn;
+            kl[(c * 16 + r) * 64 + lane] = o;
+            MQ[(size_t)(48 + r) * 3072 + 1024 + h * 128 + c * 64 + lane] = (bf16)f2bf(o);
+        }
+#pragma unroll
+        for (int hf = 0; hf < 2; ++hf) { const float v = C1[(size_t)r * 3072 + 2048 + h * 128 + hf * 64 + lane] * rs; vl[r * 128 + hf * 64 + lane] = v;
+            MQ[(size_t)(48 + r) * 3072 + 2048 + h * 128 + hf * 64 + lane] = (bf16)f2bf(v); }
+    }
+    asm volatile("s_waitcnt lgkmcnt(0)" ::: "memory");
+#pragma unroll 1
+    for (int r = 0; r < 16; ++r) {
+        const float rs = rsqrtf(mrs[r] * (1.0f / 1024.0f) + 1e-6f);
+        const float cs = rope[(r * 32 + i) * 2], sn = rope[(r * 32 + i) * 2 + 1];
+        float q0, q1;
+        { float x = C1[(size_t)r * 3072 + h * 128 + lane] * rs; const float ss = wave_sum(x * x); x = x * rsqrtf(ss * (1.0f / 64.0f) + 1e-6f) * qg[lane];
+          const float pr = __shfl_xor(x, 32); q0 = (lane < 32 ? x * cs - pr * sn : x * cs + pr * sn) * pg8::QSCALE_; }
+        { float x = C1[(size_t)r * 3072 + h * 128 + 64 + lane] * rs; const float ss = wave_sum(x * x); x = x * rsqrtf(ss * (1.0f / 64.0f) + 1e-6f) * qg[lane];
+          const float pr = __shfl_xor(x, 32); q1 = (lane < 32 ? x * cs - pr * sn : x * cs + pr * sn) * pg8::QSCALE_; }
+        float l0 = 0.f, l1 = 0.f, o0a = 0.f, o0b = 0.f, o1a = 0.f, o1b = 0.f;
+#pragma unroll 1
+        for (int rp = 0; rp <= r; ++rp) {
+            const float s0 = wave_sum(q0 * kl[rp * 64 + lane]), s1 = wave_sum(q1 * kl[(16 + rp) * 64 + lane]);
+            const float p0 = __builtin_amdgcn_exp2f(s0), p1 = __builtin_amdgcn_exp2f(s1); l0 += p0; l1 += p1;
+            const float va = vl[rp * 128 + lane], vb = vl[rp * 128 + 64 + lane];
+            o0a += p0 * va; o0b += p0 * vb; o1a += p1 * va; o1b += p1 * vb;
+        }
+        const float oa = o0a / l0 - lam * o1a / l1, ob = o0b / l0 - lam * o1b / l1;
+        const float rn = rsqrtf(wave_sum(oa * oa + ob * ob) * (1.0f / 128.0f) + 1e-6f) * 0.8f;
+        OM[(size_t)r * 1024 + h * 128 + lane] = (bf16)f2bf(oa * rn * subg[lane]); OM[(size_t)r * 1024 + h * 128 + 64 + lane] = (bf16)f2bf(ob * rn * subg[64 + lane]);
+    }
+}
+__device__ __forceinline__ void meta_e3(const Args& a, LAS unsigned char* lds, int wave, int lane) {
+    unsigned char* ws = a.ws; const float* meta = a.in[1]; const float* C2 = (const float*)(ws + WS_MC2); float* H1 = (float*)(ws + WS_MH1);
+    const float* C3 = (const float*)(ws + WS_MC3); bf16* HID = (bf16*)(ws + WS_MHID); LAS float* rsl = (LAS float*)lds;
+#pragma unroll
+    for (int rr = 0; rr < 2; ++rr) { const int r = 2 * wave + rr; float s = 0.f;
+#pragma unroll
+        for (int j = 0; j < 4; ++j) { const f32x4 v = *((const f32x4*)(meta + (size_t)r * D) + 64 * j + lane) + *((const f32x4*)(C2 + (size_t)r * D) + 64 * j + lane);
+            *((f32x4*)(H1 + (size_t)r * D) + 64 * j + lane) = v; s += (v[0] * v[0] + v[1] * v[1]) + (v[2] * v[2] + v[3] * v[3]); }
+        s = wave_sum(s); if (lane == 0) rsl[r] = rsqrtf(s * (1.0f / 1024.0f) + 1e-6f); }
+    __syncthreads();
+    for (int e = wave * 64 + lane; e < 16 * DFF; e += NWAVES * 64) { const int r = e / DFF, j = e - r * DFF; const float rs = rsl[r];
+        const float g = C3[(size_t)r * NGU + j] * rs, u = C3[(size_t)r * NGU + DFF + j] * rs;
+        HID[e] = (bf16)f2bf(g * __builtin_amdgcn_rcpf(1.0f + __expf(-g)) * u); }
+    __syncthreads();
+}
+__device__ __forceinline__ void meta_e5(const Args& a, LAS unsigned char* lds, int wave, int lane) {
+    unsigned char* ws = a.ws; const float* H1 = (const float*)(ws + WS_MH1); const float* C4 = (const float*)(ws + WS_MC4);
+    const float* C5 = (const float*)(ws + WS_MC5); bf16* MZ = (bf16*)(ws + WS_MZ); LAS float* rsl = (LAS float*)lds;
+#pragma unroll
+    for (int rr = 0; rr < 2; ++rr) { const int r = 2 * wave + rr; float s = 0.f;
+#pragma unroll
+        for (int j = 0; j < 4; ++j) { const f32x4 v = *((const f32x4*)(H1 + (size_t)r * D) + 64 * j + lane) + *((const f32x4*)(C4 + (size_t)r * D) + 64 * j + lane);
+            s += (v[0] * v[0] + v[1] * v[1]) + (v[2] * v[2] + v[3] * v[3]); }
+        s = wave_sum(s); if (lane == 0) rsl[r] = rsqrtf(s * (1.0f / 1024.0f) + 1e-6f); }
+    __syncthreads();
+    for (int e = wave * 64 + lane; e < 16 * D; e += NWAVES * 64) { const int r = e >> 10, j = e & 1023; const float rs = rsl[r];
+        MZ[e] = (bf16)f2bf((C5[(size_t)r * 2048 + j] * rs) * (C5[(size_t)r * 2048 + 1024 + j] * rs)); }
+    __syncthreads();
 }
 __device__ __forceinline__ void conv_phase(const Args& a, int lane, int gw, int NGW) {
     const bf16* Z = (const bf16*)(a.ws + WS_BIG); const bf16* GB = Z + (size_t)MP * D; bf16* Y = (bf16*)(a.ws + WS_O); const float* cw = a.in[14];
@@ -615,7 +738,8 @@
         float w0[8], w1[8], w2[8], zm2[8], zm1[8];
 #pragma unroll
         for (int e = 0; e < 8; ++e) { w0[e] = cw[col + e]; w1[e] = cw[D + col + e]; w2[e] = cw[2 * D + col + e]; zm2[e] = 0.f; zm1[e] = 0.f; }
-        if (p0 != 0) { const v4u a2 = *(const v4u*)(Z + (size_t)(row0 - 2) * D + col), a1 = *(const v4u*)(Z + (size_t)(row0 - 1) * D + col);
+        { const bf16* MZ = (const bf16*)(a.ws + WS_MZ);
+          const v4u a2 = *(const v4u*)(p0 != 0 ? Z + (size_t)(row0 - 2) * D + col : MZ + 14 * D + col), a1 = *(const v4u*)(p0 != 0 ? Z + (size_t)(row0 - 1) * D + col : MZ + 15 * D + col);
 #pragma unroll
             for (int e = 0; e < 4; ++e) { zm2[2 * e] = __uint_as_float(a2[e] << 16); zm2[2 * e + 1] = __uint_as_float(a2[e] & 0xffff0000u); zm1[2 * e] = __uint_as_float(a1[e] << 16); zm1[2 * e + 1] = __uint_as_float(a1[e] & 0xffff0000u); } }
 #pragma unroll 4
@@ -643,68 +767,83 @@
     __syncthreads();
     XcdBarrier bar = xcd_barrier_post((unsigned*)(ws + WS_CTL), (volatile LAS unsigned*)(lds + MISC_OFF));
 #ifndef PHASE_MASK
-#define PHASE_MASK 0x7ff
+#define PHASE_MASK 0x1fff
 #endif
 #define IN(k) (((PHASE_MASK >> (k)) & 1) && lo <= (k) && (k) < hi)
 #define SEAM(k) do { if (IN(k) && IN((k) + 1)) { if ((k) == 0) grid.sync(); else xcd_barrier(bar); } } while (0)
-    if (IN(0)) { prologue(args, lds, wave, pg8::lane_id_v(), gw, NGW); }
+    bf16* MXB = (bf16*)(ws + WS_MXB); const bf16* MQKV = (const bf16*)(ws + WS_MQKV);
+    if (IN(0)) REPS(0) { prologue(args, lds, wave, pg8::lane_id_v(), gw, NGW); }
     SEAM(0);
     if (IN(1)) {
+        skinny_gemm<0>(MXB, nullptr, nullptr, D, (const bf16*)(ws + WS_WQKV), 1, 0, NQKV / 16, (float*)(ws + WS_MC1), NQKV, gw, NGW, pg8::lane_id_v());
+    }
+    SEAM(1);
+    if (IN(2)) {
+        if (blockIdx.x == 0) meta_e1(args, lds, wave, pg8::lane_id_v());
+    }
+    SEAM(2);
+    if (IN(3)) REPS(3) {
+        skinny_gemm<0>((const bf16*)(ws + WS_MOM), nullptr, nullptr, D, (const bf16*)(ws + WS_WO), 0, 0, D / 16, (float*)(ws + WS_MC2), D, gw, NGW, pg8::lane_id_v());
         pg8::Gemm g{XB, (const bf16*)(ws + WS_WQKV), MP, NQKV, D}; pg8::StaticOrder S; S.init(MP, NQKV, G, (int)blockIdx.x);
         pg8::EpiQKV E{BIG, SSP, (const float*)(ws + WS_ROPE), args.in[5], args.in[6]};
         pg8::gemm_phase<pg8::EpiQKV, pg8::StaticOrder, true, true>(lds, g, S, E, wave);
     }
-    SEAM(1);
-    if (IN(2)) {
+    SEAM(3);
+    if (IN(4)) REPS(4) {
+        skinny_gemm<1>(nullptr, args.in[1], (const float*)(ws + WS_MC2), D, (const bf16*)(ws + WS_WGU0), 2, 0, NGU / 16, (float*)(ws + WS_MC3), NGU, gw, NGW, pg8::lane_id_v());
         const int lane = pg8::lane_id_v();
         float s1 = wave_sum(args.in[7][lane] * args.in[8][lane]), s2 = wave_sum(args.in[9][lane] * args.in[10][lane]);
         const float lam = expf(s1) - expf(s2) + 0.2f;
         for (int bh = blockIdx.x; bh < NB * 8; bh += G) { const int b = bh >> 3, h = bh & 7;
 #pragma unroll 1
-            for (int j = -1; j < 8; ++j) att::attn_unit(lds, BIG, OB, b, h, j < 0 ? 0 : 64 + 256 * j, j < 0 ? 2 : 8, lam, args.in[11], wave); }
-    }
-    SEAM(2);
-    if (IN(3)) {
+            for (int j = 0; j < 8; ++j) att::attn_unit(lds, BIG, MQKV, OB, b, h, 64 + 256 * j, 8, lam, args.in[11], wave); }
+    }
+    SEAM(4);
+    if (IN(5)) {
+        if (blockIdx.x == 0) meta_e3(args, lds, wave, pg8::lane_id_v());
         pg8::Gemm g{OB, (const bf16*)(ws + WS_WO), MP, D, D}; pg8::StaticOrder S; S.init(MP, D, G, (int)blockIdx.x);
-        pg8::EpiRes<false> E{H, XB, SSP, nullptr};
+        pg8::EpiRes<false> E{args.in[0], H, XB, SSP, nullptr};
         pg8::gemm_phase<pg8::EpiRes<false>, pg8::StaticOrder, true, true>(lds, g, S, E, wave);
     }
-    SEAM(3);
-    if (IN(4)) {
+    SEAM(5);
+    if (IN(6)) REPS(6) {
+        skinny_gemm<0>((const bf16*)(ws + WS_MHID), nullptr, nullptr, DFF, (const bf16*)(ws + WS_WD0), 0, 0, D / 16, (float*)(ws + WS_MC4), D, gw, NGW, pg8::lane_id_v());
         pg8::Gemm g{XB, (const bf16*)(ws + WS_WGU0), MP, NGU, D}; pg8::StaticOrder S; S.init(MP, NGU, G, (int)blockIdx.x);
         pg8::EpiGateUp E{BIG, SSP};
         pg8::gemm_phase<pg8::EpiGateUp, pg8::StaticOrder, true, true>(lds, g, S, E, wave);
     }
-    SEAM(4);
-    if (IN(5)) {
+    SEAM(6);
+    if (IN(7)) {
+        skinny_gemm<1>(nullptr, (const float*)(ws + WS_MH1), (const float*)(ws + WS_MC4), D, (const bf16*)(ws + WS_WIN), 3, 1024, 2048 / 16, (float*)(ws + WS_MC5), 2048, gw, NGW, pg8::lane_id_v());
         pg8::Gemm g{BIG, (const bf16*)(ws + WS_WD0), MP, D, DFF}; pg8::StaticOrder S; S.init(MP, D, G, (int)blockIdx.x);
-        pg8::EpiRes<false> E{H, XB, SSP, nullptr};
+        pg8::EpiRes<false> E{H, H, XB, SSP, nullptr};
         pg8::gemm_phase<pg8::EpiRes<false>, pg8::StaticOrder, true, true>(lds, g, S, E, wave);
     }
-    SEAM(5);
-    if (IN(6)) {
+    SEAM(7);
+    if (IN(8)) REPS(8) {
+        if (blockIdx.x == 0) meta_e5(args, lds, wave, pg8::lane_id_v());
         pg8::Gemm g{XB, (const bf16*)(ws + WS_WIN), MP, NQKV, D}; pg8::StaticOrder S; S.init(MP, NQKV, G, (int)blockIdx.x);
         pg8::EpiWin E{BIG, BIG + (size_t)MP * D, SSP};
         pg8::gemm_phase<pg8::EpiWin, pg8::StaticOrder, true, true>(lds, g, S, E, wave);
     }
-    SEAM(6);
-    if (IN(7)) { conv_phase(args, pg8::lane_id_v(), gw, NGW); }
-    SEAM(7);
-    if (IN(8)) {
+    SEAM(8);
+    if (IN(9)) REPS(9) { conv_phase(args, pg8::lane_id_v(), gw, NGW); }
+    SEAM(9);
+    if (IN(10)) {
         pg8::Gemm g{OB, (const bf16*)(ws + WS_WOUT), MP, D, D}; pg8::StaticOrder S; S.init(MP, D, G, (int)blockIdx.x);
-        pg8::EpiRes<false> E{H, XB, SSP, nullptr};
+        pg8::EpiRes<false> E{H, H, XB, SSP, nullptr};
         pg8::gemm_phase<pg8::EpiRes<false>, pg8::StaticOrder, true, true>(lds, g, S, E, wave);
     }
-    SEAM(8);
-    if (IN(9)) {
+    SEAM(10);
+    if (IN(11)) REPS(11) {
         pg8::Gemm g{XB, (const bf16*)(ws + WS_WGU1), MP, NGU, D}; pg8::StaticOrder S; S.init(MP, NGU, G, (int)blockIdx.x);
         pg8::EpiGateUp E{BIG, SSP};
         pg8::gemm_phase<pg8::EpiGateUp, pg8::StaticOrder, true, true>(lds, g, S, E, wave);
     }
-    SEAM(9);
-    if (IN(10)) {
+    SEAM(11);
+    if (IN(12)) {
         pg8::Gemm g{BIG, (const bf16*)(ws + WS_WD1), MP, D, DFF}; pg8::StaticOrder S; S.init(MP, D, G, (int)blockIdx.x);
-        pg8::EpiRes<true> E{H, nullptr, nullptr, args.out};
+        pg8::EpiRes<true> E{H, nullptr, nullptr, nullptr, args.out};
         pg8::gemm_phase<pg8::EpiRes<true>, pg8::StaticOrder, true, true>(lds, g, S, E, wave);
     }
 #undef IN
```

New measurement: 4.538 ms. 1.06x faster.
